# Kernel optimization log

Hardware: AMD Instinct MI355X
Metric: run time of the kernel (lower is better)

## Reference

```python
"""One inference step of a single-layer hybrid decoder trunk: a Griffin-style parallel-branch mixer block
with sandwich RMSNorm and adaLN conditioning, run on a prompt group and a sample group that share weights.

Branches (all read the same normalised, conditioned input h):
  A: chunked causal gMLP spatial gating, u * (tril(W_s) v_norm + b), 8 channel groups x 128 ch, chunks of 128.
  B: causal dilated sliding-window attention (LongNet mixture). Pattern g in (128,1),(512,4),(2048,16) uses
     8 heads of dim 64. Head slot j of each pattern attends the positions at distances 0, d, 2d, ..., window,
     with keys gathered by stride. The three slot-j outputs are combined, weighted by their softmax
     denominators. NoPE.
Each branch is gated by SiLU(own gate path), projected to D_MODEL, merged by per-channel sigmoid gates from h,
then passed through one output projection.

Inputs:
  x_prompt (BATCH, SEQ, D_MODEL), x_sample (DEC_BATCH, DEC_SEQ, D_MODEL)
  cache_kv_w128  (DEPTH, DEC_BATCH, min(128, PAST_LEN), 2, 8, 64)   last K/V rows of pattern (128,1)
  cache_kv_w512  (DEPTH, DEC_BATCH, min(512, PAST_LEN), 2, 8, 64)   pattern (512,4)
  cache_kv_w2048 (DEPTH, DEC_BATCH, min(2048, PAST_LEN), 2, 8, 64)  pattern (2048,16)
  c_prompt (BATCH, D_MODEL), c_sample (DEC_BATCH, D_MODEL), then the weights.
Outputs (tuple):
  y_prompt (BATCH, SEQ, D_MODEL), y_sample (DEC_BATCH, DEC_SEQ, D_MODEL),
  kv_w128_prompt (DEPTH, BATCH, min(128,SEQ), 2, 8, 64), kv_w512_prompt (DEPTH, BATCH, min(512,SEQ), 2, 8, 64),
  kv_w2048_prompt (DEPTH, BATCH, min(2048,SEQ), 2, 8, 64),
  kv_w128_sample (DEPTH, DEC_BATCH, DEC_SEQ, 2, 8, 64), kv_w512_sample (same), kv_w2048_sample (same),
  v_chunk_sample (DEPTH, DEC_BATCH, DEC_SEQ, 1024): normalised v rows of the newly opened gMLP chunk.
"""
import jax, jax.numpy as jnp
from jax import lax
import numpy as np

D_MODEL = 1024
BATCH = 8
SEQ = 2048
DEPTH = 1
DEC_BATCH = 32
DEC_SEQ = 8
PAST_LEN = 16384

CHUNK = 128
A_WIDTH = D_MODEL
A_GROUPS = 8
A_GROUP_DIM = A_WIDTH // A_GROUPS
HEAD_DIM = 64
B_SLOTS = 8
DILATED_PAIRS = ((128, 1), (512, 4), (2048, 16))
N_GROUPS_B = len(DILATED_PAIRS)
B_QKV = N_GROUPS_B * B_SLOTS * HEAD_DIM
B_OUT = B_SLOTS * HEAD_DIM
N_BRANCH = 2
IN_SIZES = (A_WIDTH, A_WIDTH, A_WIDTH, B_QKV, B_QKV, B_QKV, B_OUT, N_BRANCH * D_MODEL)
D_IN = sum(IN_SIZES)
SPLIT_IDX = tuple(int(i) for i in np.cumsum(IN_SIZES)[:-1])
EPS = 1e-6
NEG = -1e30


def _rmsnorm(x, g):
    x32 = x.astype(jnp.float32)
    y = x32 * lax.rsqrt(jnp.mean(x32 * x32, axis=-1, keepdims=True) + EPS)
    return (y * g.astype(jnp.float32)).astype(x.dtype)


def _layernorm(x, g, b):
    x32 = x.astype(jnp.float32)
    mu = jnp.mean(x32, axis=-1, keepdims=True)
    var = jnp.mean(jnp.square(x32 - mu), axis=-1, keepdims=True)
    y = (x32 - mu) * lax.rsqrt(var + EPS)
    return (y * g.astype(jnp.float32) + b.astype(jnp.float32)).astype(x.dtype)


def _dilated_prompt(q, k, v, window, dilation):
    """Causal dilated window attention over a full sequence.
    q, k, v: (B, S, H, Dh). Positions t = m*d + r are split into d strided subsequences. In each one the
    pattern becomes a causal band of n_back = window/d previous keys plus self. This band is computed with
    blocks of n_back queries attending their own block and the previous one.
    Returns unnormalised acc (B,S,H,Dh), running max m (B,S,H), denominator l (B,S,H)."""
    b, s, h, dh = q.shape
    n_back = window // dilation
    blk = n_back
    L = s // dilation
    nb = -(-L // blk)
    lp = nb * blk

    def to_phase(a):
        return a.reshape(b, L, dilation, h, dh).transpose(0, 2, 1, 3, 4)

    qp = jnp.pad(to_phase(q), ((0, 0), (0, 0), (0, lp - L), (0, 0), (0, 0)))
    pad_kv = ((0, 0), (0, 0), (blk, lp - L), (0, 0), (0, 0))
    kp = jnp.pad(to_phase(k), pad_kv)
    vp = jnp.pad(to_phase(v), pad_kv)

    def two_blocks(a):
        prev = a[:, :, :lp].reshape(b, dilation, nb, blk, h, dh)
        cur = a[:, :, blk:].reshape(b, dilation, nb, blk, h, dh)
        return jnp.concatenate([prev, cur], axis=3)

    kb, vb = two_blocks(kp), two_blocks(vp)
    qb = qp.reshape(b, dilation, nb, blk, h, dh)
    scores = jnp.einsum("bdnqhc,bdnkhc->bdnhqk", qb, kb).astype(jnp.float32) * (HEAD_DIM ** -0.5)
    qi = np.arange(lp).reshape(nb, blk, 1)
    ki = (np.arange(nb)[:, None, None] - 1) * blk + np.arange(2 * blk)[None, None, :]
    dist = qi - ki
    mask = (dist >= 0) & (dist <= n_back) & (ki >= 0)
    scores = jnp.where(mask[None, None, :, None], scores, NEG)
    m = jnp.max(scores, axis=-1)
    p = jnp.exp(scores - m[..., None])
    l = jnp.sum(p, axis=-1)
    acc = jnp.einsum("bdnhqk,bdnkhc->bdnqhc", p, vb.astype(jnp.float32))
    acc = acc.reshape(b, dilation, lp, h, dh)[:, :, :L].transpose(0, 2, 1, 3, 4).reshape(b, s, h, dh)

    def stat_back(a):
        a = a.transpose(0, 1, 2, 4, 3).reshape(b, dilation, lp, h)[:, :, :L]
        return a.transpose(0, 2, 1, 3).reshape(b, s, h)

    return acc, stat_back(m), stat_back(l)


def _dilated_sample(q, k, v, kv_cache, window, dilation):
    """New tokens read the window buffer plus themselves. Keys are gathered by stride.
    q, k, v: (Bd, T, H, Dh); kv_cache: (Bd, Lw, 2, H, Dh)."""
    lw = kv_cache.shape[1]
    t = q.shape[1]
    n_keys = window // dilation + 1
    k_all = jnp.concatenate([kv_cache[:, :, 0], k], axis=1)
    v_all = jnp.concatenate([kv_cache[:, :, 1], v], axis=1)
    idx = lw + np.arange(t)[:, None] - dilation * np.arange(n_keys)[None, :]
    valid = idx >= 0
    idx = np.maximum(idx, 0)
    kg = k_all[:, idx]
    vg = v_all[:, idx]
    scores = jnp.einsum("bthc,btkhc->bthk", q, kg).astype(jnp.float32) * (HEAD_DIM ** -0.5)
    scores = jnp.where(valid[None, :, None, :], scores, NEG)
    m = jnp.max(scores, axis=-1)
    p = jnp.exp(scores - m[..., None])
    l = jnp.sum(p, axis=-1)
    acc = jnp.einsum("bthk,btkhc->bthc", p, vg.astype(jnp.float32))
    return acc, m, l


def _layer(x, c, kv_caches, w_cond, b_cond, g_pre, w_in, ln_v_g, ln_v_b,
           w_spatial, b_spatial, w_proj_a, w_proj_b, w_out, g_post):
    bsz, s, _ = x.shape
    mod = jax.nn.silu(c) @ w_cond + b_cond
    shift, scale, gate = jnp.split(mod, 3, axis=-1)
    h = _rmsnorm(x, g_pre) * (1 + scale[:, None, :]) + shift[:, None, :]
    proj = h @ w_in
    u_a, v_a, z_a, q, k, v, z_b, gate_logits = jnp.split(proj, SPLIT_IDX, axis=-1)

    v_n = _layernorm(v_a, ln_v_g, ln_v_b)
    causal = np.tril(np.ones((CHUNK, CHUNK), dtype=bool))
    w_sp = jnp.where(causal[None], w_spatial, 0)
    if kv_caches is None:
        vg = v_n.reshape(bsz, s // CHUNK, CHUNK, A_GROUPS, A_GROUP_DIM)
        zs = jnp.einsum("gts,bnsgc->bntgc", w_sp, vg) + b_spatial.T[None, None, :, :, None]
    else:
        vg = v_n.reshape(bsz, s, A_GROUPS, A_GROUP_DIM)
        zs = jnp.einsum("gts,bsgc->btgc", w_sp[:, :s, :s], vg) + b_spatial[:, :s].T[None, :, :, None]
    y_a = u_a * zs.reshape(bsz, s, A_WIDTH) * jax.nn.silu(z_a)

    q = q.reshape(bsz, s, N_GROUPS_B, B_SLOTS, HEAD_DIM)
    k = k.reshape(bsz, s, N_GROUPS_B, B_SLOTS, HEAD_DIM)
    v = v.reshape(bsz, s, N_GROUPS_B, B_SLOTS, HEAD_DIM)
    accs, ms, ls, kv_rows = [], [], [], []
    for gi, (window, dilation) in enumerate(DILATED_PAIRS):
        qg, kg, vg_ = q[:, :, gi], k[:, :, gi], v[:, :, gi]
        if kv_caches is None:
            acc, m, l = _dilated_prompt(qg, kg, vg_, window, dilation)
            kv_rows.append(jnp.stack([kg, vg_], axis=2)[:, s - min(window, s):])
        else:
            acc, m, l = _dilated_sample(qg, kg, vg_, kv_caches[gi], window, dilation)
            kv_rows.append(jnp.stack([kg, vg_], axis=2))
        accs.append(acc)
        ms.append(m)
        ls.append(l)
    ms = jnp.stack(ms)
    m_all = jnp.max(ms, axis=0)
    wts = jnp.exp(ms - m_all)
    den = jnp.sum(wts * jnp.stack(ls), axis=0)
    attn = jnp.sum(wts[..., None] * jnp.stack(accs), axis=0) / den[..., None]
    y_b = attn.reshape(bsz, s, B_OUT).astype(x.dtype) * jax.nn.silu(z_b)

    g_a, g_b = jnp.split(jax.nn.sigmoid(gate_logits), 2, axis=-1)
    merged = g_a * (y_a @ w_proj_a) + g_b * (y_b @ w_proj_b)
    out = merged @ w_out
    x_new = x + gate[:, None, :] * _rmsnorm(out, g_post)
    return x_new, kv_rows, v_n


def setup_inputs(seed: int = 0) -> dict:
    key = jax.random.key(seed)
    ks = jax.random.split(key, 24)
    f32 = jnp.float32

    def nrm(k_, shape, scale=1.0):
        return jax.random.normal(k_, shape, f32) * scale

    def cache_shape(window):
        return (DEPTH, DEC_BATCH, min(window, PAST_LEN), 2, B_SLOTS, HEAD_DIM)

    return {
        "x_prompt": nrm(ks[0], (BATCH, SEQ, D_MODEL)),
        "x_sample": nrm(ks[1], (DEC_BATCH, DEC_SEQ, D_MODEL)),
        "cache_kv_w128": nrm(ks[2], cache_shape(DILATED_PAIRS[0][0])),
        "cache_kv_w512": nrm(ks[3], cache_shape(DILATED_PAIRS[1][0])),
        "cache_kv_w2048": nrm(ks[4], cache_shape(DILATED_PAIRS[2][0])),
        "c_prompt": nrm(ks[5], (BATCH, D_MODEL)),
        "c_sample": nrm(ks[6], (DEC_BATCH, D_MODEL)),
        "w_cond": nrm(ks[7], (DEPTH, D_MODEL, 3 * D_MODEL), D_MODEL ** -0.5),
        "b_cond": nrm(ks[8], (DEPTH, 3 * D_MODEL), 0.02),
        "g_pre": 1.0 + nrm(ks[9], (DEPTH, D_MODEL), 0.02),
        "w_in": nrm(ks[10], (DEPTH, D_MODEL, D_IN), D_MODEL ** -0.5),
        "ln_v_g": 1.0 + nrm(ks[11], (DEPTH, A_WIDTH), 0.02),
        "ln_v_b": nrm(ks[12], (DEPTH, A_WIDTH), 0.02),
        "w_spatial": nrm(ks[13], (DEPTH, A_GROUPS, CHUNK, CHUNK), CHUNK ** -0.5),
        "b_spatial": 1.0 + nrm(ks[14], (DEPTH, A_GROUPS, CHUNK), 0.02),
        "w_proj_a": nrm(ks[15], (DEPTH, A_WIDTH, D_MODEL), A_WIDTH ** -0.5),
        "w_proj_b": nrm(ks[16], (DEPTH, B_OUT, D_MODEL), B_OUT ** -0.5),
        "w_out": nrm(ks[17], (DEPTH, D_MODEL, D_MODEL), D_MODEL ** -0.5),
        "g_post": 1.0 + nrm(ks[18], (DEPTH, D_MODEL), 0.02),
    }


def reference(x_prompt, x_sample, cache_kv_w128, cache_kv_w512, cache_kv_w2048, c_prompt, c_sample,
              w_cond, b_cond, g_pre, w_in, ln_v_g, ln_v_b, w_spatial, b_spatial,
              w_proj_a, w_proj_b, w_out, g_post):
    caches = (cache_kv_w128, cache_kv_w512, cache_kv_w2048)
    y_p, y_s = x_prompt, x_sample
    kv_p = [[] for _ in DILATED_PAIRS]
    kv_s = [[] for _ in DILATED_PAIRS]
    v_rows = []
    for layer in range(DEPTH):
        params = (w_cond[layer], b_cond[layer], g_pre[layer], w_in[layer], ln_v_g[layer], ln_v_b[layer],
                  w_spatial[layer], b_spatial[layer], w_proj_a[layer], w_proj_b[layer], w_out[layer],
                  g_post[layer])
        y_p, rows_p, _ = _layer(y_p, c_prompt, None, *params)
        layer_caches = (caches[0][layer], caches[1][layer], caches[2][layer])
        y_s, rows_s, v_n_s = _layer(y_s, c_sample, layer_caches, *params)
        for gi in range(N_GROUPS_B):
            kv_p[gi].append(rows_p[gi])
            kv_s[gi].append(rows_s[gi])
        v_rows.append(v_n_s)
    return (y_p, y_s,
            jnp.stack(kv_p[0]), jnp.stack(kv_p[1]), jnp.stack(kv_p[2]),
            jnp.stack(kv_s[0]), jnp.stack(kv_s[1]), jnp.stack(kv_s[2]),
            jnp.stack(v_rows))
```

## Files before the change

### kernel.hip

```cpp
#include <hip/hip_runtime.h>
#include <hip/hip_cooperative_groups.h>
#include <cstdio>
#include <cstdint>
namespace cg = cooperative_groups;
namespace pg8 {
#define PG8_LAS __attribute__((address_space(3)))
typedef unsigned short bf16_t;
typedef short bf16x8 __attribute__((ext_vector_type(8)));
typedef float f32x4 __attribute__((ext_vector_type(4)));
typedef unsigned u32x4 __attribute__((ext_vector_type(4)));
constexpr int BM = 256, BK = 64, HALF = 128, HTB = HALF * BK * 2  , STAGE_BYTES = 8 * HTB, NXCD = 8, WGM = 8;

__host__ __device__ __forceinline__ int lds_byte(int r, int c) { const int st = (r >> 4) * 2 + (c >> 5), rr = r & 15, cc = c & 31, ob = rr * 64 + cc * 2; return st * 1024 + (ob ^ (((ob >> 9) & 1) << 5)); }
__host__ __device__ __forceinline__ void stage_rc(int b, int& R, int& C) { const int st = b / 1024, sb = b % 1024, swz = sb ^ (((sb >> 9) & 1) << 5); R = (st >> 1) * 16 + swz / 64; C = (st & 1) * 32 + (swz % 64) / 2; }
__host__ __device__ __forceinline__ int perm32(int rho) { const int n = rho >> 4, i = rho & 15; return 8 * (i >> 2) + 4 * n + (i & 3); }

struct Unit { int pm, pn; };
struct Gemm { const bf16_t* A; const bf16_t* Bt; int M, N, K; };

struct StaticOrder {
    int nM, nN, nwg, G, c;
    __host__ __device__ void init(int M, int N, int G_, int c_) { nM = M / BM; nN = N / BM; nwg = nM * nN; G = G_; c = c_; }
    __host__ __device__ bool next(int i, Unit& u) const {
        const long L = (long)i * G + c; if (L >= nwg) return false;
        int wgid = (int)L; { const int q = nwg / NXCD, r = nwg % NXCD, xcd = wgid % NXCD, off = wgid / NXCD; wgid = (xcd < r ? xcd * (q + 1) : r * (q + 1) + (xcd - r) * q) + off; }
        const int nig = WGM * nN, gid = wgid / nig, fm = gid * WGM, gsz = (nM - fm) < WGM ? (nM - fm) : WGM;
        u.pm = fm + ((wgid % nig) % gsz); u.pn = (wgid % nig) / gsz; return true;
    }
    __device__ __forceinline__ void a_ready(const Unit&) const {}
    __device__ __forceinline__ void done(const Unit&) const {}
};
__device__ __forceinline__ unsigned cvt_pk_bf16(float lo, float hi) { unsigned r; asm volatile("v_cvt_pk_bf16_f32 %0, %1, %2" : "=v"(r) : "v"(lo), "v"(hi)); return r; }
typedef float f32x2 __attribute__((ext_vector_type(2)));
template <class Epi, class Sched, bool ALIGN_EPI = false, bool SP2 = false>
__device__ __forceinline__ void gemm_phase(PG8_LAS unsigned char* lds, const Gemm g, const Sched& S, const Epi& E) {
    const int tid = threadIdx.x, wid = __builtin_amdgcn_readfirstlane(tid >> 6), lane = tid & 63, wr = wid >> 2, wc = wid & 3, fr = lane & 15, fq = lane >> 4;
    const int K = g.K, nt = K / BK;
    unsigned voffA[2], voffB[2];
#pragma unroll
    for (int i = 0; i < 2; ++i) { int R, C; stage_rc(tid * 16 + i * 8192, R, C); const int Rb = Epi::PERM ? ((R & ~31) + perm32(R & 31)) : R;
        voffA[i] = (unsigned)(R * K + C) * 2u; voffB[i] = (unsigned)(Rb * K + C) * 2u; }
    const size_t kstep = (size_t)(BK * 2);
    const size_t hstep = (size_t)HALF * K * 2;
    const size_t tstep = 2 * hstep;
    const unsigned ldsw = (unsigned)wid * 1024u;
    const int aoff = lds_byte(wr * 64 + fr, fq * 8), boff = lds_byte(wc * 32 + fr, fq * 8);
#define PG8_SA(b, h) (((b) * 2 + (h)) * HTB)
#define PG8_SB(b, h) ((4 + (b) * 2 + (h)) * HTB)
#define PG8_STAGE(bufoff, gbase, voff) do { _Pragma("unroll") for (int _i = 0; _i < 2; ++_i) \
        __builtin_amdgcn_global_load_lds((const unsigned*)((const char*)(gbase) + (voff)[_i]), (PG8_LAS unsigned*)(lds + (bufoff) + ldsw + _i * 8192), 16, 0, 0); } while (0)
#define PG8_LDA(dst, b, h) do { _Pragma("unroll") for (int m = 0; m < 4; ++m) _Pragma("unroll") for (int k = 0; k < 2; ++k) dst[m][k] = *(const PG8_LAS bf16x8*)(lds + PG8_SA(b, h) + aoff + m * 2048 + k * 1024); } while (0)
#define PG8_LDB(dst, b, h) do { _Pragma("unroll") for (int n = 0; n < 2; ++n) _Pragma("unroll") for (int k = 0; k < 2; ++k) dst[n][k] = *(const PG8_LAS bf16x8*)(lds + PG8_SB(b, h) + boff + n * 2048 + k * 1024); } while (0)
#define PG8_MMA(ai, bj, At, Bt) do { __builtin_amdgcn_s_setprio(1); _Pragma("unroll") for (int m = 0; m < 4; ++m) _Pragma("unroll") for (int n = 0; n < 2; ++n) _Pragma("unroll") for (int k = 0; k < 2; ++k) \
        acc[ai][bj][m][n] = __builtin_amdgcn_mfma_f32_16x16x32_bf16(Bt[n][k], At[m][k], acc[ai][bj][m][n], 0, 0, 0); __builtin_amdgcn_s_setprio(0); } while (0)
#define PG8_WAIT_V(n) asm volatile("s_waitcnt vmcnt(" #n ")" ::: "memory")
#define PG8_WAIT_L(n) asm volatile("s_waitcnt lgkmcnt(" #n ")" ::: "memory")
#define PG8_BAR __builtin_amdgcn_s_barrier()
#define PG8_SCHED __builtin_amdgcn_sched_barrier(0)
    Unit cur, nxt; int ui = 0;
    if (!S.next(0, cur)) return;
    f32x4 acc[2][2][4][2];
#pragma unroll
    for (int a = 0; a < 2; ++a)
#pragma unroll
        for (int b = 0; b < 2; ++b)
#pragma unroll
            for (int m = 0; m < 4; ++m)
#pragma unroll
                for (int n = 0; n < 2; ++n) acc[a][b][m][n] = (f32x4){0.f, 0.f, 0.f, 0.f};
    bf16x8 At[4][2], B0[2][2], B1[2][2];
    const char* cA = (const char*)g.A + (size_t)cur.pm * tstep; const char* cB = (const char*)g.Bt + (size_t)cur.pn * tstep;
    S.a_ready(cur);
    if constexpr (SP2) {
        PG8_STAGE(PG8_SB(0, 0), cB, voffB); PG8_STAGE(PG8_SB(0, 1), cB + hstep, voffB); PG8_STAGE(PG8_SA(0, 0), cA, voffA); PG8_STAGE(PG8_SA(0, 1), cA + hstep, voffA);
        if (wr == 1) PG8_BAR;
        PG8_WAIT_V(2); PG8_BAR;
        PG8_STAGE(PG8_SB(1, 0), cB + kstep, voffB); PG8_STAGE(PG8_SA(1, 0), cA + kstep, voffA); PG8_STAGE(PG8_SB(1, 1), cB + hstep + kstep, voffB);
        PG8_WAIT_V(6); PG8_BAR;
    } else {
        PG8_STAGE(PG8_SB(0, 0), cB, voffB); PG8_STAGE(PG8_SA(0, 0), cA, voffA); PG8_STAGE(PG8_SB(0, 1), cB + hstep, voffB); PG8_STAGE(PG8_SA(0, 1), cA + hstep, voffA);
        if (wr == 1) PG8_BAR;
        PG8_WAIT_V(4); PG8_BAR;
        PG8_STAGE(PG8_SB(1, 0), cB + kstep, voffB); PG8_STAGE(PG8_SA(1, 0), cA + kstep, voffA); PG8_STAGE(PG8_SB(1, 1), cB + hstep + kstep, voffB);
        PG8_WAIT_V(6); PG8_BAR;
    }
    for (;;) {
        const bool has_next = S.next(ui + 1, nxt);
        const char* nA = has_next ? (const char*)g.A + (size_t)nxt.pm * tstep : cA; const char* nB = has_next ? (const char*)g.Bt + (size_t)nxt.pn * tstep : cB;
        for (int t = 0; t < nt; t += 2) {
            const bool last = (t == nt - 2);
            const char* a1 = cA + (size_t)(t + 1) * kstep;
            const char* a2 = last ? nA : cA + (size_t)(t + 2) * kstep; const char* b2 = last ? nB : cB + (size_t)(t + 2) * kstep;
            const char* a3 = a2 + kstep; const char* b3 = b2 + kstep;
            if (last && has_next) S.a_ready(nxt);
            if constexpr (SP2) {
            PG8_LDB(B0, 0, 0); PG8_LDB(B1, 0, 1); PG8_SCHED; PG8_LDA(At, 0, 0); PG8_STAGE(PG8_SA(1, 1), a1 + hstep, voffA);
            PG8_WAIT_V(8); PG8_WAIT_L(0); PG8_BAR; PG8_MMA(0, 0, At, B0); PG8_MMA(0, 1, At, B1); PG8_BAR; PG8_SCHED;
            PG8_LDA(At, 0, 1); PG8_STAGE(PG8_SB(0, 0), b2, voffB); PG8_STAGE(PG8_SB(0, 1), b2 + hstep, voffB); PG8_STAGE(PG8_SA(0, 0), a2, voffA);
            PG8_WAIT_V(8); PG8_WAIT_L(0); PG8_BAR; PG8_MMA(1, 0, At, B0); PG8_MMA(1, 1, At, B1); PG8_BAR; PG8_SCHED;
            PG8_LDB(B0, 1, 0); PG8_LDB(B1, 1, 1); PG8_SCHED; PG8_LDA(At, 1, 0); PG8_STAGE(PG8_SA(0, 1), a2 + hstep, voffA);
            PG8_WAIT_V(8); PG8_WAIT_L(0); PG8_BAR; PG8_MMA(0, 0, At, B0); PG8_MMA(0, 1, At, B1); PG8_BAR; PG8_SCHED;
            PG8_LDA(At, 1, 1); PG8_STAGE(PG8_SB(1, 0), b3, voffB); PG8_STAGE(PG8_SB(1, 1), b3 + hstep, voffB); PG8_STAGE(PG8_SA(1, 0), a3, voffA);
            PG8_WAIT_V(8); PG8_WAIT_L(0); PG8_BAR; PG8_MMA(1, 0, At, B0); PG8_MMA(1, 1, At, B1); PG8_BAR; PG8_SCHED;
            } else {
            PG8_LDB(B0, 0, 0); PG8_SCHED; PG8_LDA(At, 0, 0); PG8_STAGE(PG8_SA(1, 1), a1 + hstep, voffA);
            PG8_WAIT_L(8); PG8_BAR; PG8_WAIT_L(0); PG8_MMA(0, 0, At, B0); PG8_BAR; PG8_SCHED;
            PG8_LDB(B1, 0, 1); PG8_STAGE(PG8_SB(0, 0), b2, voffB);
            PG8_BAR; PG8_WAIT_L(0); PG8_MMA(0, 1, At, B1); PG8_BAR;
            PG8_LDA(At, 0, 1); PG8_STAGE(PG8_SA(0, 0), a2, voffA);
            PG8_BAR; PG8_WAIT_L(0); PG8_MMA(1, 0, At, B0); PG8_BAR; PG8_SCHED;
            PG8_STAGE(PG8_SB(0, 1), b2 + hstep, voffB);
            PG8_WAIT_V(6); PG8_BAR; PG8_MMA(1, 1, At, B1); PG8_BAR;
            PG8_LDB(B0, 1, 0); PG8_SCHED; PG8_LDA(At, 1, 0); PG8_STAGE(PG8_SA(0, 1), a2 + hstep, voffA);
            PG8_WAIT_L(8); PG8_BAR; PG8_WAIT_L(0); PG8_MMA(0, 0, At, B0); PG8_BAR; PG8_SCHED;
            PG8_LDB(B1, 1, 1); PG8_STAGE(PG8_SB(1, 0), b3, voffB);
            PG8_BAR; PG8_WAIT_L(0); PG8_MMA(0, 1, At, B1); PG8_BAR;
            PG8_LDA(At, 1, 1); PG8_STAGE(PG8_SA(1, 0), a3, voffA);
            PG8_BAR; PG8_WAIT_L(0); PG8_MMA(1, 0, At, B0); PG8_BAR; PG8_SCHED;
            PG8_STAGE(PG8_SB(1, 1), b3 + hstep, voffB);
            PG8_WAIT_V(6); PG8_BAR; PG8_MMA(1, 1, At, B1); PG8_BAR;
            }
        }
        if constexpr (ALIGN_EPI) { if (wr == 0) PG8_BAR; }
        if constexpr (!Epi::AFTER_DRAIN) { E(acc, cur, wr, wc, fr, fq); S.done(cur); }
        if (!has_next) break;
#pragma unroll
        for (int a = 0; a < 2; ++a)
#pragma unroll
            for (int b = 0; b < 2; ++b)
#pragma unroll
                for (int m = 0; m < 4; ++m)
#pragma unroll
                    for (int n = 0; n < 2; ++n) acc[a][b][m][n] = (f32x4){0.f, 0.f, 0.f, 0.f};
        cur = nxt; cA = nA; cB = nB; ++ui;
        if constexpr (ALIGN_EPI) { if (wr == 1) PG8_BAR; }
    }
    PG8_WAIT_V(0);
    if constexpr (!ALIGN_EPI) { if (wr == 0) PG8_BAR; }
    PG8_BAR;
    if constexpr (Epi::AFTER_DRAIN) { E.fused(acc, cur, wr, wc, fr, fq, lds, wid, lane); S.done(cur); }
#undef PG8_SA
#undef PG8_SB
#undef PG8_STAGE
#undef PG8_LDA
#undef PG8_LDB
#undef PG8_MMA
#undef PG8_WAIT_V
#undef PG8_WAIT_L
#undef PG8_BAR
#undef PG8_SCHED
}
}

#define GAS __attribute__((address_space(1)))
#define LAS __attribute__((address_space(3)))
typedef unsigned short bf16;
typedef unsigned v4u __attribute__((ext_vector_type(4)));
typedef unsigned v2u __attribute__((ext_vector_type(2)));
typedef float f32x4 __attribute__((ext_vector_type(4)));
typedef float f32x2 __attribute__((ext_vector_type(2)));
typedef short bf16x8 __attribute__((ext_vector_type(8)));

constexpr int NWAVES = 8, NTHR = 512;
constexpr int DM = 1024, NBP = 8, SEQ = 2048, NBS = 32, TS = 8;
constexpr int MP = NBP * SEQ, MS = NBS * TS, MT = MP + MS;
constexpr int DIN = 10240;
constexpr int C_U = 0, C_V = 1024, C_Z = 2048, C_Q = 3072, C_K = 4608, C_VV = 6144, C_ZB = 7680, C_GA = 8192, C_GB = 9216;
constexpr float EPS = 1e-6f;
constexpr size_t O_Y = 0, O_KVP0 = (size_t)MT * DM, O_KVP1 = O_KVP0 + (size_t)8 * 128 * 1024, O_KVP2 = O_KVP1 + (size_t)8 * 512 * 1024,
                 O_KVS0 = O_KVP2 + (size_t)8 * 2048 * 1024, O_KVS1 = O_KVS0 + 262144, O_KVS2 = O_KVS1 + 262144, O_VCH = O_KVS2 + 262144, O_END = O_VCH + 262144;
constexpr size_t MiB = 1u << 20;
constexpr size_t WS_WIN = 2 * MiB, WS_WPA = 22 * MiB, WS_WPB = 24 * MiB, WS_WOUT = 25 * MiB, WS_MOD = 27 * MiB, WS_VST = 29 * MiB, WS_ML = 32 * MiB,
                 WS_H = 36 * MiB, WS_YA = 70 * MiB, WS_YB = 104 * MiB, WS_MRG = 122 * MiB, WS_O3 = 156 * MiB, WS_PART = 206 * MiB, WS_OUT = 272 * MiB,
                 WS_PROJ = 340 * MiB, WS_END = 672 * MiB;
static_assert(WS_PROJ + (size_t)MT * DIN * 2 <= WS_END, "ws map");
constexpr int LDS_BYTES = 147456;

#define LDS_WAIT() asm volatile("s_waitcnt lgkmcnt(0)" ::: "memory")
__device__ __forceinline__ unsigned f2bf(float f) { unsigned u = __builtin_bit_cast(unsigned, f); return (u + 0x7fffu + ((u >> 16) & 1u)) >> 16; }
typedef __bf16 bf16x2_t __attribute__((ext_vector_type(2)));
__device__ __forceinline__ unsigned pk2(float lo, float hi) { const f32x2 v = {lo, hi}; return __builtin_bit_cast(unsigned, __builtin_convertvector(v, bf16x2_t)); }
__device__ __forceinline__ float bflo(unsigned w) { return __builtin_bit_cast(float, w << 16); }
__device__ __forceinline__ float bfhi(unsigned w) { return __builtin_bit_cast(float, w & 0xffff0000u); }
__device__ __forceinline__ float bf2f(bf16 h) { return __builtin_bit_cast(float, (unsigned)h << 16); }
__device__ __forceinline__ float sigm(float x) { return 1.f / (1.f + __expf(-x)); }
__device__ __forceinline__ float silu(float x) { return x / (1.f + __expf(-x)); }
__device__ __forceinline__ float wave_sum(float v) {
#pragma unroll
    for (int o = 1; o < 64; o <<= 1) v += __shfl_xor(v, o);
    return v;
}
__device__ __forceinline__ float wave_max(float v) {
#pragma unroll
    for (int o = 1; o < 64; o <<= 1) v = fmaxf(v, __shfl_xor(v, o));
    return v;
}
__device__ __forceinline__ float rdlane(float v, int l) { return __builtin_bit_cast(float, __builtin_amdgcn_readlane(__builtin_bit_cast(int, v), l)); }

#define XB_TMO      128
#define XB_XCNT(j)  (256  + 64 * (j))
#define XB_XSUB(j)  (1280 + 64 * (j))
#define XB_XGEN(j)  (2304 + 64 * (j))
#define XB_TOP      3328
#define XB_TOPGEN   3392
#define XCD_BAR_WORDS 3456
#define XB_SPIN_CAP (1u << 18)

__device__ __forceinline__ unsigned xb_ld(unsigned* p)              { return __hip_atomic_load(p, __ATOMIC_RELAXED, __HIP_MEMORY_SCOPE_AGENT); }
__device__ __forceinline__ unsigned xb_add(unsigned* p, unsigned v) { return __hip_atomic_fetch_add(p, v, __ATOMIC_RELAXED, __HIP_MEMORY_SCOPE_AGENT); }
__device__ __forceinline__ unsigned xb_xcc_id() { return (unsigned)__builtin_amdgcn_s_getreg((3 << 11) | 20) & 0xFu; }
#define XB_SPIN(cond, bar) do { unsigned _sp = 0; while (cond) { __builtin_amdgcn_s_sleep(1); \
    if ((++_sp & 255u) == 0u) { if (xb_ld(&(bar)[XB_TMO])) break; if (_sp > XB_SPIN_CAP) { atomicAdd(&(bar)[XB_TMO], 1u); break; } } } } while (0)

struct XcdBarrier {
    unsigned* bar; unsigned x;
    volatile LAS unsigned* st;
};

__device__ __forceinline__ XcdBarrier xcd_barrier_post(unsigned* bar, volatile LAS unsigned* st) {
    XcdBarrier b; b.bar = bar; b.x = xb_xcc_id(); b.st = st;
    if (threadIdx.x == 0) (void)xb_add(&bar[XB_XCNT(b.x)], 1u);
    return b;
}
__device__ __forceinline__ void xcd_barrier_complete(unsigned* bar, unsigned x, unsigned& nloc, unsigned& nx) {
    const unsigned G = gridDim.x * gridDim.y * gridDim.z;
    unsigned sum, cnt, mine, sp = 0u;
    for (;;) {
        sum = 0u; cnt = 0u; mine = 0u;
#pragma unroll
        for (unsigned j = 0; j < 16; ++j) { const unsigned c = xb_ld(&bar[XB_XCNT(j)]); sum += c; cnt += (c > 0u) ? 1u : 0u; mine = (j == x) ? c : mine; }
        if (sum == G) break;
        __builtin_amdgcn_s_sleep(1);
        if ((++sp & 255u) == 0u) { if (xb_ld(&bar[XB_TMO])) break; if (sp > XB_SPIN_CAP) { atomicAdd(&bar[XB_TMO], 1u); break; } }
    }
    nloc = mine > 0u ? mine : 1u; nx = cnt > 0u ? cnt : 1u;
}

__device__ __forceinline__ void xcd_barrier(const XcdBarrier& b) {
    asm volatile("s_waitcnt vmcnt(0)" ::: "memory");
    __syncthreads();
    if (threadIdx.x == 0) {
        unsigned* bar = b.bar;
        __builtin_amdgcn_s_waitcnt(0);
        unsigned nloc = b.st[0], nx = b.st[1];
        if (nloc == 0u) { xcd_barrier_complete(bar, b.x, nloc, nx); b.st[0] = nloc; b.st[1] = nx; }
        const unsigned old = xb_add(&bar[XB_XSUB(b.x)], 1u);
        const unsigned gen = old / nloc;
        if (old + 1u == (gen + 1u) * nloc) {
            __builtin_amdgcn_fence(__ATOMIC_RELEASE, "agent");
            asm volatile("s_waitcnt vmcnt(0)" ::: "memory");
            const unsigned og = xb_add(&bar[XB_TOP], 1u);
            const unsigned tg = og / nx;
            if (og + 1u == (tg + 1u) * nx) xb_add(&bar[XB_TOPGEN], 1u);
            else XB_SPIN(xb_ld(&bar[XB_TOPGEN]) == tg, bar);
            __builtin_amdgcn_fence(__ATOMIC_ACQUIRE, "agent");
            xb_add(&bar[XB_XGEN(b.x)], 1u);
            asm volatile("s_waitcnt vmcnt(0)" ::: "memory");
        } else {
            XB_SPIN(xb_ld(&bar[XB_XGEN(b.x)]) == gen, bar);
            __builtin_amdgcn_fence(__ATOMIC_ACQUIRE, "agent");
            asm volatile("s_waitcnt vmcnt(0)" ::: "memory");
        }
    }
    __syncthreads();
}

namespace pg8 {
struct EpiProj {
    static constexpr bool PERM = true, AFTER_DRAIN = false;
    bf16_t* P; float* out; float* vst;
    __device__ __forceinline__ void operator()(const f32x4 (&acc)[2][2][4][2], const Unit& u, int wr, int wc, int fr, int fq) const {
        const int row0 = u.pm * BM + wr * 64 + fr;
        const int colt = u.pn * BM + wc * 32 + 8 * fq;
#pragma unroll
        for (int ai = 0; ai < 2; ++ai)
#pragma unroll
            for (int m = 0; m < 4; ++m) { bf16_t* rowp = P + (size_t)(row0 + ai * HALF + m * 16) * DIN + colt;
#pragma unroll
                for (int bj = 0; bj < 2; ++bj) { const f32x4 v0 = acc[ai][bj][m][0], v1 = acc[ai][bj][m][1];
                    u32x4 w; w.x = cvt_pk_bf16(v0[0], v0[1]); w.y = cvt_pk_bf16(v0[2], v0[3]); w.z = cvt_pk_bf16(v1[0], v1[1]); w.w = cvt_pk_bf16(v1[2], v1[3]);
                    *(u32x4*)(rowp + bj * HALF) = w; } }
        if (u.pn >= 4 && u.pn < 8) {
#pragma unroll
            for (int ai = 0; ai < 2; ++ai)
#pragma unroll
                for (int m = 0; m < 4; ++m) { float s = 0.f, q = 0.f;
#pragma unroll
                    for (int bj = 0; bj < 2; ++bj)
#pragma unroll
                        for (int n = 0; n < 2; ++n) { const f32x4 x = acc[ai][bj][m][n]; s += (x[0] + x[1]) + (x[2] + x[3]); q += (x[0] * x[0] + x[1] * x[1]) + (x[2] * x[2] + x[3] * x[3]); }
                    s += __shfl_xor(s, 16); s += __shfl_xor(s, 32); q += __shfl_xor(q, 16); q += __shfl_xor(q, 32);
                    if (fq == 0) { float* d = vst + ((size_t)(row0 + ai * HALF + m * 16) * 16 + (u.pn - 4) * 4 + wc) * 2; *(f32x2*)d = (f32x2){s, q}; } }
        }
        if (u.pn >= 18 && u.pn < 30) {
            const int kv = u.pn >= 24 ? 1 : 0; const int t = u.pn - 18 - 6 * kv; const int g = t >> 1, half = t & 1;
            const int dcol = kv * 512 + half * 256 + wc * 32 + 8 * fq;
            const int R = g == 0 ? 128 : (g == 1 ? 512 : 2048);
            const size_t obp = g == 0 ? O_KVP0 : (g == 1 ? O_KVP1 : O_KVP2), obs = g == 0 ? O_KVS0 : (g == 1 ? O_KVS1 : O_KVS2);
#pragma unroll
            for (int ai = 0; ai < 2; ++ai)
#pragma unroll
                for (int m = 0; m < 4; ++m) { const int row = row0 + ai * HALF + m * 16; float* base = nullptr;
                    if (row < MP) { const int b = row >> 11, s = row & 2047, r = s - (2048 - R); if (r >= 0) base = out + obp + (size_t)(b * R + r) * 1024 + dcol; }
                    else base = out + obs + (size_t)(row - MP) * 1024 + dcol;
                    if (base) {
#pragma unroll
                        for (int bj = 0; bj < 2; ++bj)
#pragma unroll
                            for (int n = 0; n < 2; ++n) *(f32x4*)(base + bj * HALF + 4 * n) = acc[ai][bj][m][n]; } }
        }
    }
};
struct EpiGateA {
    static constexpr bool PERM = true, AFTER_DRAIN = false;
    const bf16_t* P; bf16_t* part;
    __device__ __forceinline__ void operator()(const f32x4 (&acc)[2][2][4][2], const Unit& u, int wr, int wc, int fr, int fq) const {
        const int row0 = u.pm * BM + wr * 64 + fr; const int colt = u.pn * BM + wc * 32 + 8 * fq;
#pragma unroll
        for (int ai = 0; ai < 2; ++ai)
#pragma unroll
            for (int m = 0; m < 4; ++m) { const size_t row = (size_t)(row0 + ai * HALF + m * 16); const bf16_t* gp = P + row * DIN + C_GA + colt; bf16_t* pp = part + row * DM + colt;
#pragma unroll
                for (int bj = 0; bj < 2; ++bj) { const u32x4 gw = *(const u32x4*)(gp + bj * HALF); const f32x4 a0 = acc[ai][bj][m][0], a1 = acc[ai][bj][m][1];
                    f32x4 o0, o1; o0[0] = a0[0] * sigm(bflo(gw.x)); o0[1] = a0[1] * sigm(bfhi(gw.x)); o0[2] = a0[2] * sigm(bflo(gw.y)); o0[3] = a0[3] * sigm(bfhi(gw.y));
                    o1[0] = a1[0] * sigm(bflo(gw.z)); o1[1] = a1[1] * sigm(bfhi(gw.z)); o1[2] = a1[2] * sigm(bflo(gw.w)); o1[3] = a1[3] * sigm(bfhi(gw.w));
                    u32x4 w; w.x = cvt_pk_bf16(o0[0], o0[1]); w.y = cvt_pk_bf16(o0[2], o0[3]); w.z = cvt_pk_bf16(o1[0], o1[1]); w.w = cvt_pk_bf16(o1[2], o1[3]);
                    *(u32x4*)(pp + bj * HALF) = w; } }
    }
};
struct EpiGateB {
    static constexpr bool PERM = true, AFTER_DRAIN = false;
    const bf16_t* P; const bf16_t* part; bf16_t* mrg;
    __device__ __forceinline__ void operator()(const f32x4 (&acc)[2][2][4][2], const Unit& u, int wr, int wc, int fr, int fq) const {
        const int row0 = u.pm * BM + wr * 64 + fr; const int colt = u.pn * BM + wc * 32 + 8 * fq;
#pragma unroll
        for (int ai = 0; ai < 2; ++ai)
#pragma unroll
            for (int m = 0; m < 4; ++m) { const size_t row = (size_t)(row0 + ai * HALF + m * 16); const bf16_t* gp = P + row * DIN + C_GB + colt; const bf16_t* pp = part + row * DM + colt;
#pragma unroll
                for (int bj = 0; bj < 2; ++bj) { const u32x4 gw = *(const u32x4*)(gp + bj * HALF); const f32x4 a0 = acc[ai][bj][m][0], a1 = acc[ai][bj][m][1];
                    const u32x4 pw = *(const u32x4*)(pp + bj * HALF);
                    const f32x4 p0 = (f32x4){bflo(pw.x), bfhi(pw.x), bflo(pw.y), bfhi(pw.y)}, p1 = (f32x4){bflo(pw.z), bfhi(pw.z), bflo(pw.w), bfhi(pw.w)};
                    f32x4 o0, o1; o0[0] = p0[0] + a0[0] * sigm(bflo(gw.x)); o0[1] = p0[1] + a0[1] * sigm(bfhi(gw.x)); o0[2] = p0[2] + a0[2] * sigm(bflo(gw.y)); o0[3] = p0[3] + a0[3] * sigm(bfhi(gw.y));
                    o1[0] = p1[0] + a1[0] * sigm(bflo(gw.z)); o1[1] = p1[1] + a1[1] * sigm(bfhi(gw.z)); o1[2] = p1[2] + a1[2] * sigm(bflo(gw.w)); o1[3] = p1[3] + a1[3] * sigm(bfhi(gw.w));
                    u32x4 w; w.x = cvt_pk_bf16(o0[0], o0[1]); w.y = cvt_pk_bf16(o0[2], o0[3]); w.z = cvt_pk_bf16(o1[0], o1[1]); w.w = cvt_pk_bf16(o1[2], o1[3]);
                    *(u32x4*)(mrg + row * DM + colt + bj * HALF) = w; } }
    }
};
struct EpiF32 {
    static constexpr bool PERM = true, AFTER_DRAIN = false;
    bf16_t* O;
    __device__ __forceinline__ void operator()(const f32x4 (&acc)[2][2][4][2], const Unit& u, int wr, int wc, int fr, int fq) const {
        const int row0 = u.pm * BM + wr * 64 + fr; const int colt = u.pn * BM + wc * 32 + 8 * fq;
#pragma unroll
        for (int ai = 0; ai < 2; ++ai)
#pragma unroll
            for (int m = 0; m < 4; ++m) { bf16_t* pp = O + (size_t)(row0 + ai * HALF + m * 16) * DM + colt;
#pragma unroll
                for (int bj = 0; bj < 2; ++bj) { const f32x4 v0 = acc[ai][bj][m][0], v1 = acc[ai][bj][m][1];
                    u32x4 w; w.x = cvt_pk_bf16(v0[0], v0[1]); w.y = cvt_pk_bf16(v0[2], v0[3]); w.z = cvt_pk_bf16(v1[0], v1[1]); w.w = cvt_pk_bf16(v1[2], v1[3]);
                    *(u32x4*)(pp + bj * HALF) = w; } }
    }
};
}

__device__ __forceinline__ void p0_transpose_item(const float* W, int K, int N, bf16* WT, int row_off, LAS float* scr, int item, int lane) {
    const int nblk = N / 32, kb = item / nblk, nb = item % nblk, k0 = 64 * kb, n0 = 32 * nb;
#pragma unroll
    for (int i = 0; i < 32; ++i) { const int kk = 2 * i + (lane >> 5); scr[kk * 33 + (lane & 31)] = W[(size_t)(k0 + kk) * N + n0 + (lane & 31)]; }
    LDS_WAIT(); asm volatile("" ::: "memory");
    const int c = lane & 7;
#pragma unroll
    for (int j = 0; j < 4; ++j) { const int n = (lane >> 3) + 8 * j; const LAS float* s = scr + (8 * c) * 33 + n;
        v4u o; o.x = pk2(s[0 * 33], s[1 * 33]); o.y = pk2(s[2 * 33], s[3 * 33]); o.z = pk2(s[4 * 33], s[5 * 33]); o.w = pk2(s[6 * 33], s[7 * 33]);
        *(GAS v4u*)(WT + (size_t)(row_off + n0 + n) * K + k0 + 8 * c) = o; }
    LDS_WAIT(); asm volatile("" ::: "memory");
}
__device__ __forceinline__ void mod_task(int task, const float* cp, const float* cs, const float* Wc, const float* bc, float* MODP, LAS unsigned char* lds, int tid, int wave, int lane) {
    const int chunk = task >> 2, kq = task & 3;
    const int k0 = kq * 256 + wave * 32;
    float sc[40], acc[40];
#pragma unroll
    for (int r = 0; r < 40; ++r) { const float* crow = (r < 8) ? cp + r * 1024 : cs + (r - 8) * 1024; sc[r] = silu(crow[k0 + (lane & 31)]); acc[r] = 0.f; }
    const float* wp = Wc + (size_t)k0 * 3072 + chunk * 64 + lane;
#pragma unroll 8
    for (int kk = 0; kk < 32; ++kk) { const float wv = wp[(size_t)kk * 3072];
#pragma unroll
        for (int r = 0; r < 40; ++r) acc[r] += rdlane(sc[r], kk) * wv; }
    LAS float* red = (LAS float*)lds;
#pragma unroll
    for (int r = 0; r < 40; ++r) red[(wave * 40 + r) * 64 + lane] = acc[r];
    __syncthreads();
    for (int idx = tid; idx < 2560; idx += NTHR) { const int r = idx >> 6, cl = idx & 63; float s = 0.f;
#pragma unroll
        for (int w = 0; w < 8; ++w) s += red[(w * 40 + r) * 64 + cl];
        if (kq == 0) s += bc[chunk * 64 + cl];
        MODP[((size_t)kq * 40 + r) * 3072 + chunk * 64 + cl] = s; }
    __syncthreads();
}

typedef short s16x4 __attribute__((ext_vector_type(4)));
__device__ __forceinline__ s16x4 lds_tr(const LAS bf16* p) { return __builtin_bit_cast(s16x4, __builtin_amdgcn_ds_read_tr16_b64_v4i16((LAS s16x4*)p)); }
__device__ __forceinline__ void att_decode(int idx, int& g, int& b, int& h, int& d, int& n, int& r) {
    g = idx >> 10; int rem = idx & 1023; b = rem >> 7; rem &= 127; h = rem >> 4; const int sub = rem & 15;
    if (g == 0) { d = 1; n = sub; r = 0; } else if (g == 1) { d = 4; r = sub >> 2; n = sub & 3; } else { d = 16; r = sub; n = 0; }
}
__device__ __forceinline__ void att_prefetch(int idx, const bf16* PROJ, int tid, int wave, int lane, v4u (&kk)[4], v4u (&vv)[4], bf16x8& Q0, bf16x8& Q1) {
    int g, b, h, d, n, r; att_decode(idx, g, b, h, d, n, r);
    const int key = tid >> 1, half = tid & 1; const int m = 128 * (n - 1) + key;
    if (m >= 0) { const size_t row = (size_t)b * 2048 + (size_t)d * m + r; const bf16* src = PROJ + row * DIN + g * 512 + h * 64 + half * 32;
#pragma unroll
        for (int c = 0; c < 4; ++c) { kk[c] = *(const v4u*)(src + C_K + 8 * c); vv[c] = *(const v4u*)(src + C_VV + 8 * c); } }
    else {
#pragma unroll
        for (int c = 0; c < 4; ++c) { kk[c] = (v4u){0u, 0u, 0u, 0u}; vv[c] = (v4u){0u, 0u, 0u, 0u}; } }
    const int fr = lane & 15, fq = lane >> 4; const int i = 16 * wave + fr;
    const size_t rowq = (size_t)b * 2048 + (size_t)d * (128 * n + i) + r;
    const bf16* qsrc = PROJ + rowq * DIN + C_Q + g * 512 + h * 64 + 8 * fq;
    Q0 = *(const bf16x8*)qsrc; Q1 = *(const bf16x8*)(qsrc + 32);
}
__device__ __forceinline__ void att_compute(int idx, bf16* O3, float* ML, LAS unsigned char* lds, int wave, int lane, const bf16x8 Q0, const bf16x8 Q1) {
    int g, b, h, d, n, r; att_decode(idx, g, b, h, d, n, r);
    const LAS bf16* Ks = (const LAS bf16*)lds;
    const LAS bf16* Vs = (const LAS bf16*)(lds + 36864);
    const int fr = lane & 15, fq = lane >> 4;
    const int i = 16 * wave + fr;
    const size_t rowq = (size_t)b * 2048 + (size_t)d * (128 * n + i) + r;
    const int start = wave & ~1; const int lo = (n == 0) ? 8 : start;
    f32x4 S[10]; float mx = -1e30f;
#pragma unroll
    for (int p = 0; p < 10; ++p) { const int tile = start + p;
        if (tile >= lo) {
            const LAS bf16* kp = Ks + (tile * 16 + fr) * 72 + 8 * fq;
            const bf16x8 K0 = *(const LAS bf16x8*)kp, K1 = *(const LAS bf16x8*)(kp + 32);
            f32x4 s = (f32x4){0.f, 0.f, 0.f, 0.f};
            s = __builtin_amdgcn_mfma_f32_16x16x32_bf16(K0, Q0, s, 0, 0, 0); s = __builtin_amdgcn_mfma_f32_16x16x32_bf16(K1, Q1, s, 0, 0, 0);
#pragma unroll
            for (int e = 0; e < 4; ++e) { const int j = tile * 16 + 4 * fq + e; const bool valid = (j >= i) && (j <= i + 128); s[e] = valid ? s[e] * 0.125f : -1e30f; mx = fmaxf(mx, s[e]); }
            S[p] = s;
        } else S[p] = (f32x4){-1e30f, -1e30f, -1e30f, -1e30f};
    }
    mx = fmaxf(mx, __shfl_xor(mx, 16)); mx = fmaxf(mx, __shfl_xor(mx, 32));
    float l = 0.f;
#pragma unroll
    for (int p = 0; p < 10; ++p)
#pragma unroll
        for (int e = 0; e < 4; ++e) { const float ex = __expf(S[p][e] - mx); S[p][e] = ex; l += ex; }
    l += __shfl_xor(l, 16); l += __shfl_xor(l, 32);
    f32x4 O[4];
#pragma unroll
    for (int dt = 0; dt < 4; ++dt) O[dt] = (f32x4){0.f, 0.f, 0.f, 0.f};
#pragma unroll
    for (int pp = 0; pp < 5; ++pp) {
        if (start + 2 * pp >= lo) {
            v4u pw; pw.x = pk2(S[2 * pp][0], S[2 * pp][1]); pw.y = pk2(S[2 * pp][2], S[2 * pp][3]); pw.z = pk2(S[2 * pp + 1][0], S[2 * pp + 1][1]); pw.w = pk2(S[2 * pp + 1][2], S[2 * pp + 1][3]);
            const bf16x8 Pf = __builtin_bit_cast(bf16x8, pw);
            const LAS bf16* vbase = Vs + ((start + 2 * pp) * 16 + 4 * fq + (fr >> 2)) * 72 + 4 * (fr & 3);
#pragma unroll
            for (int dt = 0; dt < 4; ++dt) { const s16x4 va = lds_tr(vbase + 16 * dt), vb = lds_tr(vbase + 16 * 72 + 16 * dt);
                const bf16x8 Vf = (bf16x8){va[0], va[1], va[2], va[3], vb[0], vb[1], vb[2], vb[3]};
                O[dt] = __builtin_amdgcn_mfma_f32_16x16x32_bf16(Vf, Pf, O[dt], 0, 0, 0); }
        }
    }
    const float inv = 1.f / l;
    bf16* op = O3 + ((size_t)g * MT + rowq) * 512 + h * 64 + 4 * fq;
#pragma unroll
    for (int dt = 0; dt < 4; ++dt) { v2u w; w.x = pk2(O[dt][0] * inv, O[dt][1] * inv); w.y = pk2(O[dt][2] * inv, O[dt][3] * inv); *(v2u*)(op + 16 * dt) = w; }
    if (fq == 0) { float* mp = ML + (((size_t)g * MT + rowq) * 8 + h) * 2; *(f32x2*)mp = (f32x2){mx, l}; }
}

__device__ __forceinline__ void gmlp_item(int idx, const bf16* PROJ, const float* VST, const float* Wsp, const float* bsp, const float* lng, const float* lnb, bf16* YA,
                                          LAS unsigned char* lds, int tid, int wave, int lane) {
    const int ci = idx >> 3, g = idx & 7; const int row0 = ci * 128;
    LAS bf16* VN = (LAS bf16*)lds;
    LAS bf16* WS = (LAS bf16*)(lds + 34816);
    const int s = tid >> 2, cp = tid & 3;
    const int fr = lane & 15, fq = lane >> 4;
    const int t = 16 * wave + fr;
    const f32x4 st0 = ((const f32x4*)(VST + (size_t)(row0 + s) * 32))[2 * cp], st1 = ((const f32x4*)(VST + (size_t)(row0 + s) * 32))[2 * cp + 1];
    const bf16* vp = PROJ + (size_t)(row0 + s) * DIN + C_V + g * 128 + cp * 32;
    v4u vraw[4];
#pragma unroll
    for (int c = 0; c < 4; ++c) vraw[c] = *(const v4u*)(vp + 8 * c);
    const float* wp = Wsp + ((size_t)g * 128 + s) * 128 + cp * 32;
    f32x4 wv[8];
#pragma unroll
    for (int c = 0; c < 8; ++c) wv[c] = ((const f32x4*)wp)[c];
    const size_t rowt = (size_t)row0 + t;
    const bf16* up = PROJ + rowt * DIN + g * 128 + 4 * fq;
    v2u uu[8], zz[8];
#pragma unroll
    for (int ct = 0; ct < 8; ++ct) { uu[ct] = *(const v2u*)(up + C_U + 16 * ct); zz[ct] = *(const v2u*)(up + C_Z + 16 * ct); }
    const float bs = bsp[g * 128 + t];
    float sm = (st0[0] + st0[2]) + (st1[0] + st1[2]), sq = (st0[1] + st0[3]) + (st1[1] + st1[3]);
    sm += __shfl_xor(sm, 1); sm += __shfl_xor(sm, 2); sq += __shfl_xor(sq, 1); sq += __shfl_xor(sq, 2);
    const float mu = sm * (1.f / 1024.f); const float rstd = rsqrtf(sq * (1.f / 1024.f) - mu * mu + EPS);
#pragma unroll
    for (int c = 0; c < 4; ++c) { const f32x4 a = wv[2 * c], b2 = wv[2 * c + 1]; const int s0 = cp * 32 + 8 * c;
        float v[8] = {a[0], a[1], a[2], a[3], b2[0], b2[1], b2[2], b2[3]};
#pragma unroll
        for (int e = 0; e < 8; ++e) v[e] = (s0 + e <= s) ? v[e] : 0.f;
        v4u w; w.x = pk2(v[0], v[1]); w.y = pk2(v[2], v[3]); w.z = pk2(v[4], v[5]); w.w = pk2(v[6], v[7]);
        *(LAS v4u*)(WS + s * 136 + s0) = w; }
#pragma unroll
    for (int c = 0; c < 4; ++c) { const v4u raw = vraw[c]; const int ch = g * 128 + cp * 32 + 8 * c;
        const f32x4 g0 = *(const f32x4*)(lng + ch), g1 = *(const f32x4*)(lng + ch + 4), b0 = *(const f32x4*)(lnb + ch), b1 = *(const f32x4*)(lnb + ch + 4);
        v4u w;
        w.x = pk2((bflo(raw.x) - mu) * rstd * g0[0] + b0[0], (bfhi(raw.x) - mu) * rstd * g0[1] + b0[1]);
        w.y = pk2((bflo(raw.y) - mu) * rstd * g0[2] + b0[2], (bfhi(raw.y) - mu) * rstd * g0[3] + b0[3]);
        w.z = pk2((bflo(raw.z) - mu) * rstd * g1[0] + b1[0], (bfhi(raw.z) - mu) * rstd * g1[1] + b1[1]);
        w.w = pk2((bflo(raw.w) - mu) * rstd * g1[2] + b1[2], (bfhi(raw.w) - mu) * rstd * g1[3] + b1[3]);
        *(LAS v4u*)(VN + s * 136 + cp * 32 + 8 * c) = w; }
    __syncthreads();
    const int nks = (wave >> 1) + 1;
    f32x4 acc[8];
#pragma unroll
    for (int ct = 0; ct < 8; ++ct) acc[ct] = (f32x4){0.f, 0.f, 0.f, 0.f};
#pragma unroll
    for (int ks = 0; ks < 4; ++ks) {
        if (ks < nks) { const bf16x8 Wf = *(const LAS bf16x8*)(WS + t * 136 + 32 * ks + 8 * fq);
            const LAS bf16* vb = VN + (32 * ks + 8 * fq + (fr >> 2)) * 136 + 4 * (fr & 3);
#pragma unroll
            for (int ct = 0; ct < 8; ++ct) { const s16x4 va = lds_tr(vb + 16 * ct), vb2 = lds_tr(vb + 4 * 136 + 16 * ct);
                const bf16x8 Vf = (bf16x8){va[0], va[1], va[2], va[3], vb2[0], vb2[1], vb2[2], vb2[3]};
                acc[ct] = __builtin_amdgcn_mfma_f32_16x16x32_bf16(Vf, Wf, acc[ct], 0, 0, 0); } }
    }
    bf16* yp = YA + rowt * DM + g * 128 + 4 * fq;
#pragma unroll
    for (int ct = 0; ct < 8; ++ct) {
        const float y0 = bflo(uu[ct].x) * (acc[ct][0] + bs) * silu(bflo(zz[ct].x)), y1 = bfhi(uu[ct].x) * (acc[ct][1] + bs) * silu(bfhi(zz[ct].x));
        const float y2 = bflo(uu[ct].y) * (acc[ct][2] + bs) * silu(bflo(zz[ct].y)), y3 = bfhi(uu[ct].y) * (acc[ct][3] + bs) * silu(bfhi(zz[ct].y));
        v2u w; w.x = pk2(y0, y1); w.y = pk2(y2, y3); *(v2u*)(yp + 16 * ct) = w; }
    __syncthreads();
}

__device__ __forceinline__ void gmlp_sample_item(int b, const bf16* PROJ, const float* VST, const float* Wsp, const float* bsp, const float* lng, const float* lnb, bf16* YA, float* out,
                                                 LAS unsigned char* lds, int tid, int wave, int lane) {
    const int r0 = MP + b * 8;
    LAS float* st = (LAS float*)lds;
    if (tid < 8) { const float* p = VST + (size_t)(r0 + tid) * 32; float s = 0.f, q = 0.f;
#pragma unroll
        for (int k = 0; k < 8; ++k) { const f32x4 a = ((const f32x4*)p)[k]; s += a[0] + a[2]; q += a[1] + a[3]; }
        const float mu = s * (1.f / 1024.f); const float var = q * (1.f / 1024.f) - mu * mu; st[2 * tid] = mu; st[2 * tid + 1] = rsqrtf(var + EPS); }
    __syncthreads();
    const int ch = 2 * tid, g = wave;
    const float lg0 = lng[ch], lg1 = lng[ch + 1], lb0 = lnb[ch], lb1 = lnb[ch + 1];
    float vn0[8], vn1[8];
#pragma unroll
    for (int s = 0; s < 8; ++s) { const unsigned raw = *(const unsigned*)(PROJ + (size_t)(r0 + s) * DIN + C_V + ch); const float mu = st[2 * s], rstd = st[2 * s + 1];
        vn0[s] = (bflo(raw) - mu) * rstd * lg0 + lb0; vn1[s] = (bfhi(raw) - mu) * rstd * lg1 + lb1;
        *(f32x2*)(out + O_VCH + (size_t)(b * 8 + s) * 1024 + ch) = (f32x2){vn0[s], vn1[s]}; }
#pragma unroll
    for (int t = 0; t < 8; ++t) { float z0 = bsp[g * 128 + t], z1 = z0;
#pragma unroll
        for (int s = 0; s < 8; ++s) if (s <= t) { const float w = Wsp[((size_t)g * 128 + t) * 128 + s]; z0 += w * vn0[s]; z1 += w * vn1[s]; }
        const unsigned uu = *(const unsigned*)(PROJ + (size_t)(r0 + t) * DIN + C_U + ch), zz = *(const unsigned*)(PROJ + (size_t)(r0 + t) * DIN + C_Z + ch);
        *(unsigned*)(YA + (size_t)(r0 + t) * DM + ch) = pk2(bflo(uu) * z0 * silu(bflo(zz)), bfhi(uu) * z1 * silu(bfhi(zz))); }
    __syncthreads();
}

__device__ __forceinline__ f32x4 sa_load(const bf16* PROJ, const float* cache, int b, int lw, int ix, int pcol, int ccol, bool maybe_new) {
    if (maybe_new && ix >= lw) { const v2u raw = *(const v2u*)(PROJ + (size_t)(MP + b * 8 + ix - lw) * DIN + pcol); return (f32x4){bflo(raw.x), bfhi(raw.x), bflo(raw.y), bfhi(raw.y)}; }
    const int ic = ix < lw ? ix : lw - 1;
    return *(const f32x4*)(cache + (size_t)ic * 1024 + ccol);
}
__device__ __forceinline__ void attn_sample_item(int idx, const bf16* PROJ, const float* c128, const float* c512, const float* c2048, bf16* O3, float* ML, int wave, int lane) {
    const int b = idx / 24; const int rem = idx - b * 24; const int g = rem >> 3, t = rem & 7; const int h = wave;
    const int lw = g == 0 ? 128 : (g == 1 ? 512 : 2048), d = g == 0 ? 1 : (g == 1 ? 4 : 16);
    const float* cache = (g == 0 ? c128 : (g == 1 ? c512 : c2048)) + (size_t)b * lw * 1024;
    const size_t rq = (size_t)MP + b * 8 + t;
    const int ks = lane >> 4, dq = lane & 15;
    const int hc = g * 512 + h * 64 + 4 * dq;
    const v2u qraw = *(const v2u*)(PROJ + rq * DIN + C_Q + hc);
    const float q0 = bflo(qraw.x) * 0.125f, q1 = bfhi(qraw.x) * 0.125f, q2 = bflo(qraw.y) * 0.125f, q3 = bfhi(qraw.y) * 0.125f;
    const float* kbase = cache + h * 64;
    const unsigned lo4 = 4u * (unsigned)dq;
    constexpr int NVA = 8;
    const int ixb = lw + t - d * ks;
    f32x4 kk[33], va[NVA];
#pragma unroll
    for (int it = 0; it < 33; ++it) { int ix = (it < 32 || ks == 0) ? ixb - 4 * d * it : lw + t - 128 * d; ix = ix < lw ? ix : lw - 1; kk[it] = *(const f32x4*)(kbase + ((unsigned)ix * 1024u + lo4)); }
#pragma unroll
    for (int it = 0; it < NVA; ++it) { int ix = ixb - 4 * d * it; ix = ix < lw ? ix : lw - 1; va[it] = *(const f32x4*)(kbase + ((unsigned)ix * 1024u + 512u + lo4)); }
#pragma unroll
    for (int it = 0; it < 2; ++it) { const int ix = ixb - 4 * d * it;
        if (ix >= lw) { const bf16* pr = PROJ + (size_t)(MP + b * 8 + ix - lw) * DIN + hc; const v2u rk = *(const v2u*)(pr + C_K), rv = *(const v2u*)(pr + C_VV);
            kk[it] = (f32x4){bflo(rk.x), bfhi(rk.x), bflo(rk.y), bfhi(rk.y)}; va[it] = (f32x4){bflo(rv.x), bfhi(rv.x), bflo(rv.y), bfhi(rv.y)}; } }
    float s[33]; float mx = -1e30f;
#pragma unroll
    for (int it = 0; it < 33; ++it) {
        float a = (kk[it][0] * q0 + kk[it][1] * q1) + (kk[it][2] * q2 + kk[it][3] * q3);
        a += __shfl_xor(a, 1); a += __shfl_xor(a, 2); a += __shfl_xor(a, 4); a += __shfl_xor(a, 8);
        s[it] = ((it < 32) || (ks == 0)) ? a : -1e30f; mx = fmaxf(mx, s[it]);
    }
    __builtin_amdgcn_sched_barrier(0);
    f32x4 vb[33 - NVA];
#pragma unroll
    for (int it = NVA; it < 33; ++it) { int ix = (it < 32 || ks == 0) ? ixb - 4 * d * it : lw + t - 128 * d; vb[it - NVA] = *(const f32x4*)(kbase + ((unsigned)ix * 1024u + 512u + lo4)); }
    mx = fmaxf(mx, __shfl_xor(mx, 16)); mx = fmaxf(mx, __shfl_xor(mx, 32));
    float l = 0.f;
#pragma unroll
    for (int it = 0; it < 33; ++it) { s[it] = __expf(s[it] - mx); l += s[it]; }
    l += __shfl_xor(l, 16); l += __shfl_xor(l, 32);
    f32x4 o = (f32x4){0.f, 0.f, 0.f, 0.f};
#pragma unroll
    for (int it = 0; it < NVA; ++it) o += va[it] * s[it];
#pragma unroll
    for (int it = NVA; it < 33; ++it) o += vb[it - NVA] * s[it];
#pragma unroll
    for (int e = 0; e < 4; ++e) { o[e] += __shfl_xor(o[e], 16); o[e] += __shfl_xor(o[e], 32); }
    const float inv = 1.f / l;
    if (ks == 0) { v2u w; w.x = pk2(o[0] * inv, o[1] * inv); w.y = pk2(o[2] * inv, o[3] * inv); *(v2u*)(O3 + ((size_t)g * MT + rq) * 512 + h * 64 + 4 * dq) = w; }
    if (lane == 0) { float* mp = ML + (((size_t)g * MT + rq) * 8 + h) * 2; mp[0] = mx; mp[1] = l; }
}

template <int MW, int NT>
__device__ __forceinline__ void sg_mma(f32x4 (&acc)[MW][NT], const bf16* A, const bf16* Bt, int K, int lane) {
    const int fr = lane & 15, fq = lane >> 4;
    const bf16* ap = A + (size_t)fr * K + 8 * fq; const bf16* bp = Bt + (size_t)fr * K + 8 * fq;
    constexpr int UNR = (MW * NT == 1) ? 16 : 4;
#pragma unroll UNR
    for (int ks = 0; ks < K / 32; ++ks) {
        bf16x8 a[MW], b[NT];
#pragma unroll
        for (int mi = 0; mi < MW; ++mi) a[mi] = *(const bf16x8*)(ap + (size_t)mi * 16 * K + 32 * ks);
#pragma unroll
        for (int ni = 0; ni < NT; ++ni) b[ni] = *(const bf16x8*)(bp + (size_t)ni * 16 * K + 32 * ks);
#pragma unroll
        for (int mi = 0; mi < MW; ++mi)
#pragma unroll
            for (int ni = 0; ni < NT; ++ni) acc[mi][ni] = __builtin_amdgcn_mfma_f32_16x16x32_bf16(b[ni], a[mi], acc[mi][ni], 0, 0, 0);
    }
}
__device__ __forceinline__ void sg_proj_task(int ts, const bf16* H, const bf16* WIN_T, bf16* PROJ, float* out, float* VST, int wave, int lane) {
    const int fr = lane & 15, fq = lane >> 4; const int n0 = 64 * ts; const int r0 = MP + 32 * wave;
    f32x4 acc[2][4];
#pragma unroll
    for (int mi = 0; mi < 2; ++mi)
#pragma unroll
        for (int ni = 0; ni < 4; ++ni) acc[mi][ni] = (f32x4){0.f, 0.f, 0.f, 0.f};
    sg_mma<2, 4>(acc, H + (size_t)r0 * DM, WIN_T + (size_t)n0 * DM, DM, lane);
#pragma unroll
    for (int mi = 0; mi < 2; ++mi) { const int row = r0 + 16 * mi + fr;
#pragma unroll
        for (int ni = 0; ni < 4; ++ni) { const int col = n0 + 16 * ni + 4 * fq; const f32x4 v = acc[mi][ni];
            v2u w; w.x = pk2(v[0], v[1]); w.y = pk2(v[2], v[3]); *(v2u*)(PROJ + (size_t)row * DIN + col) = w;
            if (col >= C_K && col < C_ZB) { const int kv = col >= C_VV ? 1 : 0; const int cc = col - (kv ? C_VV : C_K); const int g = cc >> 9, hc = cc & 511;
                const size_t obs = g == 0 ? O_KVS0 : (g == 1 ? O_KVS1 : O_KVS2);
                *(f32x4*)(out + obs + (size_t)(row - MP) * 1024 + kv * 512 + hc) = v; } }
        if (n0 >= C_V && n0 < C_Z) { float s = 0.f, q = 0.f;
#pragma unroll
            for (int ni = 0; ni < 4; ++ni) { const f32x4 x = acc[mi][ni]; s += (x[0] + x[1]) + (x[2] + x[3]); q += (x[0] * x[0] + x[1] * x[1]) + (x[2] * x[2] + x[3] * x[3]); }
            s += __shfl_xor(s, 16); s += __shfl_xor(s, 32); q += __shfl_xor(q, 16); q += __shfl_xor(q, 32);
            if (fq == 0) *(f32x2*)(VST + ((size_t)row * 16 + ((n0 - C_V) >> 6)) * 2) = (f32x2){s, q}; } }
}
__device__ __forceinline__ void sg_merge_task(int ts, const bf16* YA, const bf16* YB, const bf16* WPA_T, const bf16* WPB_T, const bf16* PROJ, bf16* MRG, int wave, int lane) {
    const int fr = lane & 15, fq = lane >> 4; const int n0 = 16 * (ts & 63); const int r0 = MP + 128 * (ts >> 6) + 16 * wave;
    f32x4 aa[1][1], ab[1][1]; aa[0][0] = (f32x4){0.f, 0.f, 0.f, 0.f}; ab[0][0] = (f32x4){0.f, 0.f, 0.f, 0.f};
    sg_mma<1, 1>(aa, YA + (size_t)r0 * DM, WPA_T + (size_t)n0 * DM, DM, lane);
    sg_mma<1, 1>(ab, YB + (size_t)r0 * 512, WPB_T + (size_t)n0 * 512, 512, lane);
    const size_t row = (size_t)r0 + fr; const int col = n0 + 4 * fq;
    const v2u ga = *(const v2u*)(PROJ + row * DIN + C_GA + col), gb = *(const v2u*)(PROJ + row * DIN + C_GB + col);
    const float m0 = aa[0][0][0] * sigm(bflo(ga.x)) + ab[0][0][0] * sigm(bflo(gb.x)), m1 = aa[0][0][1] * sigm(bfhi(ga.x)) + ab[0][0][1] * sigm(bfhi(gb.x));
    const float m2 = aa[0][0][2] * sigm(bflo(ga.y)) + ab[0][0][2] * sigm(bflo(gb.y)), m3 = aa[0][0][3] * sigm(bfhi(ga.y)) + ab[0][0][3] * sigm(bfhi(gb.y));
    v2u w; w.x = pk2(m0, m1); w.y = pk2(m2, m3); *(v2u*)(MRG + row * DM + col) = w;
}
__device__ __forceinline__ void sg_out_task(int ts, const bf16* MRG, const bf16* WOUT_T, bf16* OUTB, int wave, int lane) {
    const int fr = lane & 15, fq = lane >> 4; const int n0 = 16 * (ts & 63); const int r0 = MP + 128 * (ts >> 6) + 16 * wave;
    f32x4 aa[1][1]; aa[0][0] = (f32x4){0.f, 0.f, 0.f, 0.f};
    sg_mma<1, 1>(aa, MRG + (size_t)r0 * DM, WOUT_T + (size_t)n0 * DM, DM, lane);
    { v2u w; w.x = pk2(aa[0][0][0], aa[0][0][1]); w.y = pk2(aa[0][0][2], aa[0][0][3]); *(v2u*)(OUTB + ((size_t)r0 + fr) * DM + n0 + 4 * fq) = w; }
}

struct Args { const float* in[19]; float* out; unsigned char* ws; };
__global__ void __launch_bounds__(NTHR, 2) fwd_kernel(Args args) {
    extern __shared__ __attribute__((aligned(16))) unsigned char lds_raw[];
    cg::grid_group grid = cg::this_grid();
    LAS unsigned char* lds = (LAS unsigned char*)lds_raw;
    const int tid = threadIdx.x, lane = tid & 63, wave = __builtin_amdgcn_readfirstlane(tid >> 6);
    const int G = gridDim.x, bx = blockIdx.x;
    const int gw = bx * NWAVES + wave, NGW = G * NWAVES;
    const float* xp = args.in[0]; const float* xs = args.in[1];
    const float* c128 = args.in[2]; const float* c512 = args.in[3]; const float* c2048 = args.in[4];
    const float* cpr = args.in[5]; const float* csm = args.in[6]; const float* wcond = args.in[7]; const float* bcond = args.in[8]; const float* gpre = args.in[9];
    const float* win = args.in[10]; const float* lng = args.in[11]; const float* lnb = args.in[12]; const float* wsp = args.in[13]; const float* bsp = args.in[14];
    const float* wpa = args.in[15]; const float* wpb = args.in[16]; const float* wout = args.in[17]; const float* gpost = args.in[18];
    float* out = args.out; unsigned char* ws = args.ws;
    bf16* WIN_T = (bf16*)(ws + WS_WIN); bf16* WPA_T = (bf16*)(ws + WS_WPA); bf16* WPB_T = (bf16*)(ws + WS_WPB); bf16* WOUT_T = (bf16*)(ws + WS_WOUT);
    float* MOD = (float*)(ws + WS_MOD); float* VST = (float*)(ws + WS_VST); float* ML = (float*)(ws + WS_ML);
    bf16* H = (bf16*)(ws + WS_H); bf16* YA = (bf16*)(ws + WS_YA); bf16* YB = (bf16*)(ws + WS_YB); bf16* MRG = (bf16*)(ws + WS_MRG); bf16* O3 = (bf16*)(ws + WS_O3);
    bf16* PART = (bf16*)(ws + WS_PART); bf16* OUTB = (bf16*)(ws + WS_OUT); bf16* PROJ = (bf16*)(ws + WS_PROJ);

    unsigned* barw = (unsigned*)(ws + 16384);
    volatile LAS unsigned* bst = (volatile LAS unsigned*)(lds + 139264);
    if (tid < 2) bst[tid] = 0u;
    __syncthreads();
    const XcdBarrier xbar = xcd_barrier_post(barw, bst);
    if (args.ws == nullptr) grid.sync();
    if (bx < 192) mod_task(bx, cpr, csm, wcond, bcond, MOD, lds, tid, wave, lane);
    {
        LAS float* scr = (LAS float*)(lds + wave * 16384);
        constexpr int I_IN = (1024 / 64) * (DIN / 32), I_PA = (1024 / 64) * (1024 / 32), I_PB = (512 / 64) * (1024 / 32), I_OUT = I_PA;
        constexpr int NITEMS = I_IN + I_PA + I_PB + I_OUT;
        for (int it = gw; it < NITEMS; it += NGW) {
            int r = it;
            if (r < I_IN) { p0_transpose_item(win, 1024, DIN, WIN_T, 0, scr, r, lane); continue; } r -= I_IN;
            if (r < I_PA) { p0_transpose_item(wpa, 1024, 1024, WPA_T, 0, scr, r, lane); continue; } r -= I_PA;
            if (r < I_PB) { p0_transpose_item(wpb, 512, 1024, WPB_T, 0, scr, r, lane); continue; } r -= I_PB;
            p0_transpose_item(wout, 1024, 1024, WOUT_T, 0, scr, r, lane);
        }
    }
    xcd_barrier(xbar);
    for (int rb = gw; rb < MT / 8; rb += NGW) {
        const int rowb = rb * 8;
        const float* mod = MOD + (rowb < MP ? (rowb >> 11) : 8 + ((rowb - MP) >> 3)) * 3072;
        f32x4 gs[4], sh[4];
#pragma unroll
        for (int j = 0; j < 4; ++j) { const int c = 4 * lane + 256 * j; f32x4 a = (f32x4){0.f, 0.f, 0.f, 0.f}, s2 = (f32x4){1.f, 1.f, 1.f, 1.f};
#pragma unroll
            for (int q = 0; q < 4; ++q) { a += *(const f32x4*)(mod + (size_t)q * 40 * 3072 + c); s2 += *(const f32x4*)(mod + (size_t)q * 40 * 3072 + 1024 + c); }
            sh[j] = a; gs[j] = s2 * *(const f32x4*)(gpre + c); }
        const float* xb = rowb < MP ? xp + (size_t)rowb * DM : xs + (size_t)(rowb - MP) * DM;
#pragma unroll 1
        for (int i0 = 0; i0 < 8; i0 += 4) {
            f32x4 v[4][4];
#pragma unroll
            for (int i = 0; i < 4; ++i)
#pragma unroll
                for (int j = 0; j < 4; ++j) v[i][j] = ((const f32x4*)(xb + (size_t)(i0 + i) * DM))[lane + 64 * j];
#pragma unroll
            for (int i = 0; i < 4; ++i) { float ss = 0.f;
#pragma unroll
                for (int j = 0; j < 4; ++j) ss += (v[i][j][0] * v[i][j][0] + v[i][j][1] * v[i][j][1]) + (v[i][j][2] * v[i][j][2] + v[i][j][3] * v[i][j][3]);
                const float rstd = rsqrtf(wave_sum(ss) * (1.f / DM) + EPS);
#pragma unroll
                for (int j = 0; j < 4; ++j) { const int c = 4 * lane + 256 * j; const f32x4 hh = v[i][j] * rstd * gs[j] + sh[j];
                    v2u w; w.x = pk2(hh[0], hh[1]); w.y = pk2(hh[2], hh[3]); *(v2u*)(H + (size_t)(rowb + i0 + i) * DM + c) = w; } } }
    }
    xcd_barrier(xbar);
    {
        if (bx < 160) sg_proj_task(bx, H, WIN_T, PROJ, out, VST, wave, lane);
        pg8::Gemm gm{H, WIN_T, MP, DIN, DM}; pg8::StaticOrder S; S.init(MP, DIN, G, bx);
        pg8::EpiProj E{PROJ, out, VST};
        pg8::gemm_phase<pg8::EpiProj, pg8::StaticOrder, true, true>(lds, gm, S, E);
    }
    xcd_barrier(xbar);
    {
        constexpr int N_ATT = 3072, N_GM = 1024, N_SA = 768, N_SG = 32;
        const bool sa_first = false;
        if (sa_first) {
            for (int it = bx; it < N_SA; it += G) attn_sample_item(it, PROJ, c128, c512, c2048, O3, ML, wave, lane);
        }
        {
            v4u kA[4], vA[4], kB[4], vB[4]; bf16x8 qA0, qA1, qB0, qB1;
            if (bx < N_ATT) att_prefetch(bx, PROJ, tid, wave, lane, kA, vA, qA0, qA1);
            if (bx + G < N_ATT) att_prefetch(bx + G, PROJ, tid, wave, lane, kB, vB, qB0, qB1);
            const int key = tid >> 1, half = tid & 1;
            LAS bf16* kdst = (LAS bf16*)lds + key * 72 + half * 32; LAS bf16* vdst = (LAS bf16*)(lds + 36864) + key * 72 + half * 32;
            for (int it = bx; it < N_ATT; it += 2 * G) {
                {
#pragma unroll
                    for (int c = 0; c < 4; ++c) { *(LAS v4u*)(kdst + 8 * c) = kA[c]; *(LAS v4u*)(vdst + 8 * c) = vA[c]; }
                    const bf16x8 Qc0 = qA0, Qc1 = qA1;
                    __syncthreads();
                    if (it + 2 * G < N_ATT) att_prefetch(it + 2 * G, PROJ, tid, wave, lane, kA, vA, qA0, qA1);
                    att_compute(it, O3, ML, lds, wave, lane, Qc0, Qc1);
                    __syncthreads();
                }
                if (it + G < N_ATT) {
#pragma unroll
                    for (int c = 0; c < 4; ++c) { *(LAS v4u*)(kdst + 8 * c) = kB[c]; *(LAS v4u*)(vdst + 8 * c) = vB[c]; }
                    const bf16x8 Qc0 = qB0, Qc1 = qB1;
                    __syncthreads();
                    if (it + 3 * G < N_ATT) att_prefetch(it + 3 * G, PROJ, tid, wave, lane, kB, vB, qB0, qB1);
                    att_compute(it + G, O3, ML, lds, wave, lane, Qc0, Qc1);
                    __syncthreads();
                }
            }
        }
        for (int it = bx; it < N_GM; it += G) gmlp_item(it, PROJ, VST, wsp, bsp, lng, lnb, YA, lds, tid, wave, lane);
        if (!sa_first) {
            for (int it = bx; it < N_SA; it += G) attn_sample_item(it, PROJ, c128, c512, c2048, O3, ML, wave, lane);
        }
        for (int it = bx; it < N_SG; it += G) gmlp_sample_item(it, PROJ, VST, wsp, bsp, lng, lnb, YA, out, lds, tid, wave, lane);
    }
    xcd_barrier(xbar);
    for (int row = gw; row < MT; row += NGW) {
        const int head = lane >> 3;
        float mg[3], lg[3];
#pragma unroll
        for (int g = 0; g < 3; ++g) { const f32x2 a = *(const f32x2*)(ML + (((size_t)g * MT + row) * 8 + head) * 2); mg[g] = a[0]; lg[g] = a[1]; }
        const float mm = fmaxf(fmaxf(mg[0], mg[1]), mg[2]);
        float wg[3]; float den = 0.f;
#pragma unroll
        for (int g = 0; g < 3; ++g) { wg[g] = __expf(mg[g] - mm) * lg[g]; den += wg[g]; }
        const float rden = 1.f / den;
        float o[8] = {0.f, 0.f, 0.f, 0.f, 0.f, 0.f, 0.f, 0.f};
#pragma unroll
        for (int g = 0; g < 3; ++g) { const v4u raw = *(const v4u*)(O3 + ((size_t)g * MT + row) * 512 + lane * 8); const float w = wg[g] * rden;
            o[0] += w * bflo(raw.x); o[1] += w * bfhi(raw.x); o[2] += w * bflo(raw.y); o[3] += w * bfhi(raw.y); o[4] += w * bflo(raw.z); o[5] += w * bfhi(raw.z); o[6] += w * bflo(raw.w); o[7] += w * bfhi(raw.w); }
        const v4u zr = *(const v4u*)(PROJ + (size_t)row * DIN + C_ZB + lane * 8);
        v4u w; w.x = pk2(o[0] * silu(bflo(zr.x)), o[1] * silu(bfhi(zr.x))); w.y = pk2(o[2] * silu(bflo(zr.y)), o[3] * silu(bfhi(zr.y)));
        w.z = pk2(o[4] * silu(bflo(zr.z)), o[5] * silu(bfhi(zr.z))); w.w = pk2(o[6] * silu(bflo(zr.w)), o[7] * silu(bfhi(zr.w)));
        *(v4u*)(YB + (size_t)row * 512 + lane * 8) = w;
    }
    xcd_barrier(xbar);
    {
        if (bx < 128) sg_merge_task(bx, YA, YB, WPA_T, WPB_T, PROJ, MRG, wave, lane);
        pg8::Gemm gm{YA, WPA_T, MP, DM, DM}; pg8::StaticOrder S; S.init(MP, DM, G, bx);
        pg8::EpiGateA E{PROJ, PART};
        pg8::gemm_phase<pg8::EpiGateA, pg8::StaticOrder, true, true>(lds, gm, S, E);
    }
    {
        pg8::Gemm gm{YB, WPB_T, MP, DM, 512}; pg8::StaticOrder S; S.init(MP, DM, G, bx);
        pg8::EpiGateB E{PROJ, PART, MRG};
        pg8::gemm_phase<pg8::EpiGateB, pg8::StaticOrder, true, true>(lds, gm, S, E);
    }
    xcd_barrier(xbar);
    {
        if (bx < 128) sg_out_task(bx, MRG, WOUT_T, OUTB, wave, lane);
        pg8::Gemm gm{MRG, WOUT_T, MP, DM, DM}; pg8::StaticOrder S; S.init(MP, DM, G, bx);
        pg8::EpiF32 E{OUTB};
        pg8::gemm_phase<pg8::EpiF32, pg8::StaticOrder, true, true>(lds, gm, S, E);
    }
    xcd_barrier(xbar);
    for (int rb = gw; rb < MT / 8; rb += NGW) {
        const int rowb = rb * 8;
        const float* gate = MOD + (rowb < MP ? (rowb >> 11) : 8 + ((rowb - MP) >> 3)) * 3072 + 2048;
        f32x4 gt[4];
#pragma unroll
        for (int j = 0; j < 4; ++j) { const int c = 4 * lane + 256 * j; f32x4 a = (f32x4){0.f, 0.f, 0.f, 0.f};
#pragma unroll
            for (int q = 0; q < 4; ++q) a += *(const f32x4*)(gate + (size_t)q * 40 * 3072 + c);
            gt[j] = a * *(const f32x4*)(gpost + c); }
        const float* xb = rowb < MP ? xp + (size_t)rowb * DM : xs + (size_t)(rowb - MP) * DM;
#pragma unroll 1
        for (int i0 = 0; i0 < 8; i0 += 4) {
            v2u ov[4][4]; f32x4 xv[4][4];
#pragma unroll
            for (int i = 0; i < 4; ++i)
#pragma unroll
                for (int j = 0; j < 4; ++j) { ov[i][j] = ((const v2u*)(OUTB + (size_t)(rowb + i0 + i) * DM))[lane + 64 * j]; xv[i][j] = ((const f32x4*)(xb + (size_t)(i0 + i) * DM))[lane + 64 * j]; }
#pragma unroll
            for (int i = 0; i < 4; ++i) { f32x4 v[4]; float ss = 0.f;
#pragma unroll
                for (int j = 0; j < 4; ++j) { v[j] = (f32x4){bflo(ov[i][j].x), bfhi(ov[i][j].x), bflo(ov[i][j].y), bfhi(ov[i][j].y)}; ss += (v[j][0] * v[j][0] + v[j][1] * v[j][1]) + (v[j][2] * v[j][2] + v[j][3] * v[j][3]); }
                const float rstd = rsqrtf(wave_sum(ss) * (1.f / DM) + EPS);
#pragma unroll
                for (int j = 0; j < 4; ++j) { const int c = 4 * lane + 256 * j;
                    *(f32x4*)(out + (size_t)(rowb + i0 + i) * DM + c) = xv[i][j] + gt[j] * (v[j] * rstd); } } }
    }
}

extern "C" void kernel_launch(void* const* d_in, const int* in_sizes, int n_in, void* d_out, int out_size, void* d_ws, size_t ws_size, hipStream_t stream) {
    static int grid = 0;
    if (grid == 0) {
        if (n_in != 19 || (size_t)out_size != O_END || ws_size < WS_END) { fprintf(stderr, "kernel_launch: unexpected shapes: n_in %d out %d ws %zu\n", n_in, out_size, ws_size); grid = -1; return; }
        int dev = 0, cus = 0, per_cu = 0;
        if (hipGetDevice(&dev) != hipSuccess || hipDeviceGetAttribute(&cus, hipDeviceAttributeMultiprocessorCount, dev) != hipSuccess) { fprintf(stderr, "kernel_launch: device query failed\n"); grid = -1; return; }
        if (hipFuncSetAttribute((const void*)fwd_kernel, hipFuncAttributeMaxDynamicSharedMemorySize, LDS_BYTES) != hipSuccess) { fprintf(stderr, "kernel_launch: hipFuncSetAttribute failed\n"); grid = -1; return; }
        if (hipOccupancyMaxActiveBlocksPerMultiprocessor(&per_cu, (const void*)fwd_kernel, NTHR, LDS_BYTES) != hipSuccess || per_cu < 1) { fprintf(stderr, "kernel_launch: occupancy query says %d blocks per CU\n", per_cu); }
        (void)hipGetLastError();
        grid = cus;
    }
    if (grid < 0) return;
    if (hipMemsetAsync((char*)d_ws + 16384, 0, 16384, stream) != hipSuccess) { fprintf(stderr, "kernel_launch: memset of the barrier words failed\n"); return; }
    Args a{};
    for (int i = 0; i < 19; ++i) a.in[i] = (const float*)d_in[i];
    a.out = (float*)d_out; a.ws = (unsigned char*)d_ws;
    void* kargs[] = {&a};
    hipError_t e = hipLaunchCooperativeKernel((const void*)fwd_kernel, dim3(grid), dim3(NTHR), kargs, LDS_BYTES, stream);
    if (e != hipSuccess) fprintf(stderr, "kernel_launch: cooperative launch failed: %s (grid %d)\n", hipGetErrorString(e), grid);
}
```

Measured before the change: 843.1 us.

## Fuse branch projections into one K-concatenated GEMM with mid-loop gate rescale

Branch A and B projections are now one GEMM over concatenated weights (K = 1536). Partway through the K loop, a mid hook rescales the accumulators by sigmoid(gate_a)/sigmoid(gate_b), so a single epilogue applies gate_b and the intermediate PART buffer round trip disappears. Several other changes land at the same time: the gMLP phase gets software prefetch and reuses staged W_s, attention and gMLP work orders are reversed, sample-path merge and output tasks become split-K MFMA tasks spread across more blocks, and sigmoid/silu use a fast reciprocal. The gate ratio trick risks overflow or precision loss, which the -60 clamp only partly guards against.

```diff
diff --git a/kernel.hip b/kernel.hip
--- a/kernel.hip
+++ b/kernel.hip
@@ -88,6 +88,7 @@
         const bool has_next = S.next(ui + 1, nxt);
         const char* nA = has_next ? (const char*)g.A + (size_t)nxt.pm * tstep : cA; const char* nB = has_next ? (const char*)g.Bt + (size_t)nxt.pn * tstep : cB;
         for (int t = 0; t < nt; t += 2) {
+            if constexpr (Epi::HAS_MID) { if (t == Epi::MID_T) E.mid(acc, cur, wr, wc, fr, fq); }
             const bool last = (t == nt - 2);
             const char* a1 = cA + (size_t)(t + 1) * kstep;
             const char* a2 = last ? nA : cA + (size_t)(t + 2) * kstep; const char* b2 = last ? nB : cB + (size_t)(t + 2) * kstep;
@@ -183,8 +184,8 @@
 __device__ __forceinline__ float bflo(unsigned w) { return __builtin_bit_cast(float, w << 16); }
 __device__ __forceinline__ float bfhi(unsigned w) { return __builtin_bit_cast(float, w & 0xffff0000u); }
 __device__ __forceinline__ float bf2f(bf16 h) { return __builtin_bit_cast(float, (unsigned)h << 16); }
-__device__ __forceinline__ float sigm(float x) { return 1.f / (1.f + __expf(-x)); }
-__device__ __forceinline__ float silu(float x) { return x / (1.f + __expf(-x)); }
+__device__ __forceinline__ float sigm(float x) { return __builtin_amdgcn_rcpf(1.f + __expf(-x)); }
+__device__ __forceinline__ float silu(float x) { return x * __builtin_amdgcn_rcpf(1.f + __expf(-x)); }
 __device__ __forceinline__ float wave_sum(float v) {
 #pragma unroll
     for (int o = 1; o < 64; o <<= 1) v += __shfl_xor(v, o);
@@ -267,7 +268,7 @@
 
 namespace pg8 {
 struct EpiProj {
-    static constexpr bool PERM = true, AFTER_DRAIN = false;
+    static constexpr bool PERM = true, AFTER_DRAIN = false, HAS_MID = false; static constexpr int MID_T = -1;
     bf16_t* P; float* out; float* vst;
     __device__ __forceinline__ void operator()(const f32x4 (&acc)[2][2][4][2], const Unit& u, int wr, int wc, int fr, int fq) const {
         const int row0 = u.pm * BM + wr * 64 + fr;
@@ -311,44 +312,49 @@
         }
     }
 };
-struct EpiGateA {
-    static constexpr bool PERM = true, AFTER_DRAIN = false;
-    const bf16_t* P; bf16_t* part;
+struct EpiMerge {
+    static constexpr bool PERM = true, AFTER_DRAIN = false, HAS_MID = true; static constexpr int MID_T = 16;
+    const bf16_t* P; bf16_t* mrg;
+    __device__ __forceinline__ void mid(f32x4 (&acc)[2][2][4][2], const Unit& u, int wr, int wc, int fr, int fq) const {
+        int ln = (int)__builtin_amdgcn_mbcnt_hi(~0u, __builtin_amdgcn_mbcnt_lo(~0u, 0u));
+        asm volatile("" : "+v"(ln));
+        const int row0 = u.pm * BM + wr * 64 + (ln & 15); const int colt = u.pn * BM + wc * 32 + 8 * (ln >> 4);
+#pragma unroll
+        for (int ai = 0; ai < 2; ++ai)
+#pragma unroll
+            for (int m = 0; m < 4; ++m) { const size_t row = (size_t)(row0 + ai * HALF + m * 16); const bf16_t* gp = P + row * DIN + colt;
+#pragma unroll
+                for (int bj = 0; bj < 2; ++bj)
+#pragma unroll
+                    for (int n = 0; n < 2; ++n) { typedef unsigned u32x2 __attribute__((ext_vector_type(2)));
+                        const u32x2 ga = *(const u32x2*)(gp + C_GA + bj * HALF + 4 * n), gb = *(const u32x2*)(gp + C_GB + bj * HALF + 4 * n);
+                        f32x4 r;
+                        r[0] = (1.f + __expf(-fmaxf(bflo(gb.x), -60.f))) * __builtin_amdgcn_rcpf(1.f + __expf(-bflo(ga.x)));
+                        r[1] = (1.f + __expf(-fmaxf(bfhi(gb.x), -60.f))) * __builtin_amdgcn_rcpf(1.f + __expf(-bfhi(ga.x)));
+                        r[2] = (1.f + __expf(-fmaxf(bflo(gb.y), -60.f))) * __builtin_amdgcn_rcpf(1.f + __expf(-bflo(ga.y)));
+                        r[3] = (1.f + __expf(-fmaxf(bfhi(gb.y), -60.f))) * __builtin_amdgcn_rcpf(1.f + __expf(-bfhi(ga.y)));
+                        acc[ai][bj][m][n] *= r;
+                        __builtin_amdgcn_sched_barrier(0); }
+                asm volatile("" ::: "memory"); }
+    }
     __device__ __forceinline__ void operator()(const f32x4 (&acc)[2][2][4][2], const Unit& u, int wr, int wc, int fr, int fq) const {
         const int row0 = u.pm * BM + wr * 64 + fr; const int colt = u.pn * BM + wc * 32 + 8 * fq;
 #pragma unroll
         for (int ai = 0; ai < 2; ++ai)
 #pragma unroll
-            for (int m = 0; m < 4; ++m) { const size_t row = (size_t)(row0 + ai * HALF + m * 16); const bf16_t* gp = P + row * DIN + C_GA + colt; bf16_t* pp = part + row * DM + colt;
+            for (int m = 0; m < 4; ++m) { const size_t row = (size_t)(row0 + ai * HALF + m * 16); const bf16_t* gp = P + row * DIN + C_GB + colt;
 #pragma unroll
                 for (int bj = 0; bj < 2; ++bj) { const u32x4 gw = *(const u32x4*)(gp + bj * HALF); const f32x4 a0 = acc[ai][bj][m][0], a1 = acc[ai][bj][m][1];
-                    f32x4 o0, o1; o0[0] = a0[0] * sigm(bflo(gw.x)); o0[1] = a0[1] * sigm(bfhi(gw.x)); o0[2] = a0[2] * sigm(bflo(gw.y)); o0[3] = a0[3] * sigm(bfhi(gw.y));
-                    o1[0] = a1[0] * sigm(bflo(gw.z)); o1[1] = a1[1] * sigm(bfhi(gw.z)); o1[2] = a1[2] * sigm(bflo(gw.w)); o1[3] = a1[3] * sigm(bfhi(gw.w));
-                    u32x4 w; w.x = cvt_pk_bf16(o0[0], o0[1]); w.y = cvt_pk_bf16(o0[2], o0[3]); w.z = cvt_pk_bf16(o1[0], o1[1]); w.w = cvt_pk_bf16(o1[2], o1[3]);
-                    *(u32x4*)(pp + bj * HALF) = w; } }
-    }
-};
-struct EpiGateB {
-    static constexpr bool PERM = true, AFTER_DRAIN = false;
-    const bf16_t* P; const bf16_t* part; bf16_t* mrg;
-    __device__ __forceinline__ void operator()(const f32x4 (&acc)[2][2][4][2], const Unit& u, int wr, int wc, int fr, int fq) const {
-        const int row0 = u.pm * BM + wr * 64 + fr; const int colt = u.pn * BM + wc * 32 + 8 * fq;
-#pragma unroll
-        for (int ai = 0; ai < 2; ++ai)
-#pragma unroll
-            for (int m = 0; m < 4; ++m) { const size_t row = (size_t)(row0 + ai * HALF + m * 16); const bf16_t* gp = P + row * DIN + C_GB + colt; const bf16_t* pp = part + row * DM + colt;
-#pragma unroll
-                for (int bj = 0; bj < 2; ++bj) { const u32x4 gw = *(const u32x4*)(gp + bj * HALF); const f32x4 a0 = acc[ai][bj][m][0], a1 = acc[ai][bj][m][1];
-                    const u32x4 pw = *(const u32x4*)(pp + bj * HALF);
-                    const f32x4 p0 = (f32x4){bflo(pw.x), bfhi(pw.x), bflo(pw.y), bfhi(pw.y)}, p1 = (f32x4){bflo(pw.z), bfhi(pw.z), bflo(pw.w), bfhi(pw.w)};
-                    f32x4 o0, o1; o0[0] = p0[0] + a0[0] * sigm(bflo(gw.x)); o0[1] = p0[1] + a0[1] * sigm(bfhi(gw.x)); o0[2] = p0[2] + a0[2] * sigm(bflo(gw.y)); o0[3] = p0[3] + a0[3] * sigm(bfhi(gw.y));
-                    o1[0] = p1[0] + a1[0] * sigm(bflo(gw.z)); o1[1] = p1[1] + a1[1] * sigm(bfhi(gw.z)); o1[2] = p1[2] + a1[2] * sigm(bflo(gw.w)); o1[3] = p1[3] + a1[3] * sigm(bfhi(gw.w));
-                    u32x4 w; w.x = cvt_pk_bf16(o0[0], o0[1]); w.y = cvt_pk_bf16(o0[2], o0[3]); w.z = cvt_pk_bf16(o1[0], o1[1]); w.w = cvt_pk_bf16(o1[2], o1[3]);
+                    const float b[8] = {bflo(gw.x), bfhi(gw.x), bflo(gw.y), bfhi(gw.y), bflo(gw.z), bfhi(gw.z), bflo(gw.w), bfhi(gw.w)};
+                    float o[8];
+#pragma unroll
+                    for (int e = 0; e < 8; ++e) o[e] = (e < 4 ? a0[e & 3] : a1[e & 3]) * __builtin_amdgcn_rcpf(1.f + __expf(-fmaxf(b[e], -60.f)));
+                    u32x4 w; w.x = cvt_pk_bf16(o[0], o[1]); w.y = cvt_pk_bf16(o[2], o[3]); w.z = cvt_pk_bf16(o[4], o[5]); w.w = cvt_pk_bf16(o[6], o[7]);
                     *(u32x4*)(mrg + row * DM + colt + bj * HALF) = w; } }
     }
 };
 struct EpiF32 {
-    static constexpr bool PERM = true, AFTER_DRAIN = false;
+    static constexpr bool PERM = true, AFTER_DRAIN = false, HAS_MID = false; static constexpr int MID_T = -1;
     bf16_t* O;
     __device__ __forceinline__ void operator()(const f32x4 (&acc)[2][2][4][2], const Unit& u, int wr, int wc, int fr, int fq) const {
         const int row0 = u.pm * BM + wr * 64 + fr; const int colt = u.pn * BM + wc * 32 + 8 * fq;
@@ -364,7 +370,7 @@
 };
 }
 
-__device__ __forceinline__ void p0_transpose_item(const float* W, int K, int N, bf16* WT, int row_off, LAS float* scr, int item, int lane) {
+__device__ __forceinline__ void p0_transpose_item(const float* W, int K, int N, bf16* WT, int ldk, int koff, LAS float* scr, int item, int lane) {
     const int nblk = N / 32, kb = item / nblk, nb = item % nblk, k0 = 64 * kb, n0 = 32 * nb;
 #pragma unroll
     for (int i = 0; i < 32; ++i) { const int kk = 2 * i + (lane >> 5); scr[kk * 33 + (lane & 31)] = W[(size_t)(k0 + kk) * N + n0 + (lane & 31)]; }
@@ -373,7 +379,7 @@
 #pragma unroll
     for (int j = 0; j < 4; ++j) { const int n = (lane >> 3) + 8 * j; const LAS float* s = scr + (8 * c) * 33 + n;
         v4u o; o.x = pk2(s[0 * 33], s[1 * 33]); o.y = pk2(s[2 * 33], s[3 * 33]); o.z = pk2(s[4 * 33], s[5 * 33]); o.w = pk2(s[6 * 33], s[7 * 33]);
-        *(GAS v4u*)(WT + (size_t)(row_off + n0 + n) * K + k0 + 8 * c) = o; }
+        *(GAS v4u*)(WT + (size_t)(n0 + n) * ldk + koff + k0 + 8 * c) = o; }
     LDS_WAIT(); asm volatile("" ::: "memory");
 }
 __device__ __forceinline__ void mod_task(int task, const float* cp, const float* cs, const float* Wc, const float* bc, float* MODP, LAS unsigned char* lds, int tid, int wave, int lane) {
@@ -402,7 +408,7 @@
 typedef short s16x4 __attribute__((ext_vector_type(4)));
 __device__ __forceinline__ s16x4 lds_tr(const LAS bf16* p) { return __builtin_bit_cast(s16x4, __builtin_amdgcn_ds_read_tr16_b64_v4i16((LAS s16x4*)p)); }
 __device__ __forceinline__ void att_decode(int idx, int& g, int& b, int& h, int& d, int& n, int& r) {
-    g = idx >> 10; int rem = idx & 1023; b = rem >> 7; rem &= 127; h = rem >> 4; const int sub = rem & 15;
+    b = 7 - idx / 384; int rem = idx % 384; g = rem >> 7; rem &= 127; h = rem >> 4; const int sub = rem & 15;
     if (g == 0) { d = 1; n = sub; r = 0; } else if (g == 1) { d = 4; r = sub >> 2; n = sub & 3; } else { d = 16; r = sub; n = 0; }
 }
 __device__ __forceinline__ void att_prefetch(int idx, const bf16* PROJ, int tid, int wave, int lane, v4u (&kk)[4], v4u (&vv)[4], bf16x8& Q0, bf16x8& Q1) {
@@ -469,69 +475,75 @@
     if (fq == 0) { float* mp = ML + (((size_t)g * MT + rowq) * 8 + h) * 2; *(f32x2*)mp = (f32x2){mx, l}; }
 }
 
-__device__ __forceinline__ void gmlp_item(int idx, const bf16* PROJ, const float* VST, const float* Wsp, const float* bsp, const float* lng, const float* lnb, bf16* YA,
-                                          LAS unsigned char* lds, int tid, int wave, int lane) {
-    const int ci = idx >> 3, g = idx & 7; const int row0 = ci * 128;
+#define GM_PREFETCH(idx_) do { const int ci_ = 127 - ((idx_) >> 3), g_ = (idx_) & 7; const int r0_ = ci_ * 128; \
+        st0 = ((const f32x4*)(VST + (size_t)(r0_ + s) * 32))[2 * cp]; st1 = ((const f32x4*)(VST + (size_t)(r0_ + s) * 32))[2 * cp + 1]; \
+        const bf16* vp_ = PROJ + (size_t)(r0_ + s) * DIN + C_V + g_ * 128 + cp * 32; \
+        _Pragma("unroll") for (int c = 0; c < 4; ++c) vraw[c] = *(const v4u*)(vp_ + 8 * c); \
+        const bf16* up_ = PROJ + (size_t)(r0_ + t) * DIN + g_ * 128 + 4 * fq; \
+        _Pragma("unroll") for (int ct = 0; ct < 8; ++ct) { uu[ct] = *(const v2u*)(up_ + C_U + 16 * ct); zz[ct] = *(const v2u*)(up_ + C_Z + 16 * ct); } } while (0)
+__device__ __forceinline__ void gmlp_phase(int bx, int G, int n_items, const bf16* PROJ, const float* VST, const float* Wsp, const float* bsp, const float* lng, const float* lnb, bf16* YA,
+                                           LAS unsigned char* lds, int tid, int wave, int lane) {
     LAS bf16* VN = (LAS bf16*)lds;
     LAS bf16* WS = (LAS bf16*)(lds + 34816);
     const int s = tid >> 2, cp = tid & 3;
     const int fr = lane & 15, fq = lane >> 4;
     const int t = 16 * wave + fr;
-    const f32x4 st0 = ((const f32x4*)(VST + (size_t)(row0 + s) * 32))[2 * cp], st1 = ((const f32x4*)(VST + (size_t)(row0 + s) * 32))[2 * cp + 1];
-    const bf16* vp = PROJ + (size_t)(row0 + s) * DIN + C_V + g * 128 + cp * 32;
-    v4u vraw[4];
-#pragma unroll
-    for (int c = 0; c < 4; ++c) vraw[c] = *(const v4u*)(vp + 8 * c);
-    const float* wp = Wsp + ((size_t)g * 128 + s) * 128 + cp * 32;
-    f32x4 wv[8];
-#pragma unroll
-    for (int c = 0; c < 8; ++c) wv[c] = ((const f32x4*)wp)[c];
-    const size_t rowt = (size_t)row0 + t;
-    const bf16* up = PROJ + rowt * DIN + g * 128 + 4 * fq;
-    v2u uu[8], zz[8];
-#pragma unroll
-    for (int ct = 0; ct < 8; ++ct) { uu[ct] = *(const v2u*)(up + C_U + 16 * ct); zz[ct] = *(const v2u*)(up + C_Z + 16 * ct); }
-    const float bs = bsp[g * 128 + t];
-    float sm = (st0[0] + st0[2]) + (st1[0] + st1[2]), sq = (st0[1] + st0[3]) + (st1[1] + st1[3]);
-    sm += __shfl_xor(sm, 1); sm += __shfl_xor(sm, 2); sq += __shfl_xor(sq, 1); sq += __shfl_xor(sq, 2);
-    const float mu = sm * (1.f / 1024.f); const float rstd = rsqrtf(sq * (1.f / 1024.f) - mu * mu + EPS);
-#pragma unroll
-    for (int c = 0; c < 4; ++c) { const f32x4 a = wv[2 * c], b2 = wv[2 * c + 1]; const int s0 = cp * 32 + 8 * c;
-        float v[8] = {a[0], a[1], a[2], a[3], b2[0], b2[1], b2[2], b2[3]};
-#pragma unroll
-        for (int e = 0; e < 8; ++e) v[e] = (s0 + e <= s) ? v[e] : 0.f;
-        v4u w; w.x = pk2(v[0], v[1]); w.y = pk2(v[2], v[3]); w.z = pk2(v[4], v[5]); w.w = pk2(v[6], v[7]);
-        *(LAS v4u*)(WS + s * 136 + s0) = w; }
-#pragma unroll
-    for (int c = 0; c < 4; ++c) { const v4u raw = vraw[c]; const int ch = g * 128 + cp * 32 + 8 * c;
-        const f32x4 g0 = *(const f32x4*)(lng + ch), g1 = *(const f32x4*)(lng + ch + 4), b0 = *(const f32x4*)(lnb + ch), b1 = *(const f32x4*)(lnb + ch + 4);
-        v4u w;
-        w.x = pk2((bflo(raw.x) - mu) * rstd * g0[0] + b0[0], (bfhi(raw.x) - mu) * rstd * g0[1] + b0[1]);
-        w.y = pk2((bflo(raw.y) - mu) * rstd * g0[2] + b0[2], (bfhi(raw.y) - mu) * rstd * g0[3] + b0[3]);
-        w.z = pk2((bflo(raw.z) - mu) * rstd * g1[0] + b1[0], (bfhi(raw.z) - mu) * rstd * g1[1] + b1[1]);
-        w.w = pk2((bflo(raw.w) - mu) * rstd * g1[2] + b1[2], (bfhi(raw.w) - mu) * rstd * g1[3] + b1[3]);
-        *(LAS v4u*)(VN + s * 136 + cp * 32 + 8 * c) = w; }
-    __syncthreads();
-    const int nks = (wave >> 1) + 1;
-    f32x4 acc[8];
-#pragma unroll
-    for (int ct = 0; ct < 8; ++ct) acc[ct] = (f32x4){0.f, 0.f, 0.f, 0.f};
-#pragma unroll
-    for (int ks = 0; ks < 4; ++ks) {
-        if (ks < nks) { const bf16x8 Wf = *(const LAS bf16x8*)(WS + t * 136 + 32 * ks + 8 * fq);
-            const LAS bf16* vb = VN + (32 * ks + 8 * fq + (fr >> 2)) * 136 + 4 * (fr & 3);
-#pragma unroll
-            for (int ct = 0; ct < 8; ++ct) { const s16x4 va = lds_tr(vb + 16 * ct), vb2 = lds_tr(vb + 4 * 136 + 16 * ct);
-                const bf16x8 Vf = (bf16x8){va[0], va[1], va[2], va[3], vb2[0], vb2[1], vb2[2], vb2[3]};
-                acc[ct] = __builtin_amdgcn_mfma_f32_16x16x32_bf16(Vf, Wf, acc[ct], 0, 0, 0); } }
-    }
-    bf16* yp = YA + rowt * DM + g * 128 + 4 * fq;
-#pragma unroll
-    for (int ct = 0; ct < 8; ++ct) {
-        const float y0 = bflo(uu[ct].x) * (acc[ct][0] + bs) * silu(bflo(zz[ct].x)), y1 = bfhi(uu[ct].x) * (acc[ct][1] + bs) * silu(bfhi(zz[ct].x));
-        const float y2 = bflo(uu[ct].y) * (acc[ct][2] + bs) * silu(bflo(zz[ct].y)), y3 = bfhi(uu[ct].y) * (acc[ct][3] + bs) * silu(bfhi(zz[ct].y));
-        v2u w; w.x = pk2(y0, y1); w.y = pk2(y2, y3); *(v2u*)(yp + 16 * ct) = w; }
-    __syncthreads();
+    int g_staged = -1;
+    f32x4 st0, st1; v4u vraw[4]; v2u uu[8], zz[8];
+    int it = bx;
+    if (it < n_items) GM_PREFETCH(it);
+    for (; it < n_items; it += G) {
+        const int ci = 127 - (it >> 3), g = it & 7; const int row0 = ci * 128;
+        if (g != g_staged) {
+            const float* wp = Wsp + ((size_t)g * 128 + s) * 128 + cp * 32;
+#pragma unroll
+            for (int c = 0; c < 4; ++c) { const f32x4 a = ((const f32x4*)wp)[2 * c], b2 = ((const f32x4*)wp)[2 * c + 1]; const int s0 = cp * 32 + 8 * c;
+                float v[8] = {a[0], a[1], a[2], a[3], b2[0], b2[1], b2[2], b2[3]};
+#pragma unroll
+                for (int e = 0; e < 8; ++e) v[e] = (s0 + e <= s) ? v[e] : 0.f;
+                v4u w; w.x = pk2(v[0], v[1]); w.y = pk2(v[2], v[3]); w.z = pk2(v[4], v[5]); w.w = pk2(v[6], v[7]);
+                *(LAS v4u*)(WS + s * 136 + s0) = w; }
+            g_staged = g;
+        }
+        float sm = (st0[0] + st0[2]) + (st1[0] + st1[2]), sq = (st0[1] + st0[3]) + (st1[1] + st1[3]);
+        sm += __shfl_xor(sm, 1); sm += __shfl_xor(sm, 2); sq += __shfl_xor(sq, 1); sq += __shfl_xor(sq, 2);
+        const float mu = sm * (1.f / 1024.f); const float rstd = rsqrtf(sq * (1.f / 1024.f) - mu * mu + EPS);
+#pragma unroll
+        for (int c = 0; c < 4; ++c) { const v4u raw = vraw[c]; const int ch = g * 128 + cp * 32 + 8 * c;
+            const f32x4 g0 = *(const f32x4*)(lng + ch), g1 = *(const f32x4*)(lng + ch + 4), b0 = *(const f32x4*)(lnb + ch), b1 = *(const f32x4*)(lnb + ch + 4);
+            v4u w;
+            w.x = pk2((bflo(raw.x) - mu) * rstd * g0[0] + b0[0], (bfhi(raw.x) - mu) * rstd * g0[1] + b0[1]);
+            w.y = pk2((bflo(raw.y) - mu) * rstd * g0[2] + b0[2], (bfhi(raw.y) - mu) * rstd * g0[3] + b0[3]);
+            w.z = pk2((bflo(raw.z) - mu) * rstd * g1[0] + b1[0], (bfhi(raw.z) - mu) * rstd * g1[1] + b1[1]);
+            w.w = pk2((bflo(raw.w) - mu) * rstd * g1[2] + b1[2], (bfhi(raw.w) - mu) * rstd * g1[3] + b1[3]);
+            *(LAS v4u*)(VN + s * 136 + cp * 32 + 8 * c) = w; }
+        v2u cu[8], cz[8];
+#pragma unroll
+        for (int ct = 0; ct < 8; ++ct) { cu[ct] = uu[ct]; cz[ct] = zz[ct]; }
+        __syncthreads();
+        if (it + G < n_items) GM_PREFETCH(it + G);
+        const int nks = (wave >> 1) + 1;
+        f32x4 acc[8];
+#pragma unroll
+        for (int ct = 0; ct < 8; ++ct) acc[ct] = (f32x4){0.f, 0.f, 0.f, 0.f};
+#pragma unroll
+        for (int ks = 0; ks < 4; ++ks) {
+            if (ks < nks) { const bf16x8 Wf = *(const LAS bf16x8*)(WS + t * 136 + 32 * ks + 8 * fq);
+                const LAS bf16* vb = VN + (32 * ks + 8 * fq + (fr >> 2)) * 136 + 4 * (fr & 3);
+#pragma unroll
+                for (int ct = 0; ct < 8; ++ct) { const s16x4 va = lds_tr(vb + 16 * ct), vb2 = lds_tr(vb + 4 * 136 + 16 * ct);
+                    const bf16x8 Vf = (bf16x8){va[0], va[1], va[2], va[3], vb2[0], vb2[1], vb2[2], vb2[3]};
+                    acc[ct] = __builtin_amdgcn_mfma_f32_16x16x32_bf16(Vf, Wf, acc[ct], 0, 0, 0); } }
+        }
+        const float bs = bsp[g * 128 + t];
+        bf16* yp = YA + ((size_t)row0 + t) * 1536 + g * 128 + 4 * fq;
+#pragma unroll
+        for (int ct = 0; ct < 8; ++ct) {
+            const float y0 = bflo(cu[ct].x) * (acc[ct][0] + bs) * silu(bflo(cz[ct].x)), y1 = bfhi(cu[ct].x) * (acc[ct][1] + bs) * silu(bfhi(cz[ct].x));
+            const float y2 = bflo(cu[ct].y) * (acc[ct][2] + bs) * silu(bflo(cz[ct].y)), y3 = bfhi(cu[ct].y) * (acc[ct][3] + bs) * silu(bfhi(cz[ct].y));
+            v2u w; w.x = pk2(y0, y1); w.y = pk2(y2, y3); *(v2u*)(yp + 16 * ct) = w; }
+        __syncthreads();
+    }
 }
 
 __device__ __forceinline__ void gmlp_sample_item(int b, const bf16* PROJ, const float* VST, const float* Wsp, const float* bsp, const float* lng, const float* lnb, bf16* YA, float* out,
@@ -555,7 +567,7 @@
 #pragma unroll
         for (int s = 0; s < 8; ++s) if (s <= t) { const float w = Wsp[((size_t)g * 128 + t) * 128 + s]; z0 += w * vn0[s]; z1 += w * vn1[s]; }
         const unsigned uu = *(const unsigned*)(PROJ + (size_t)(r0 + t) * DIN + C_U + ch), zz = *(const unsigned*)(PROJ + (size_t)(r0 + t) * DIN + C_Z + ch);
-        *(unsigned*)(YA + (size_t)(r0 + t) * DM + ch) = pk2(bflo(uu) * z0 * silu(bflo(zz)), bfhi(uu) * z1 * silu(bfhi(zz))); }
+        *(unsigned*)(YA + (size_t)(r0 + t) * 1536 + ch) = pk2(bflo(uu) * z0 * silu(bflo(zz)), bfhi(uu) * z1 * silu(bfhi(zz))); }
     __syncthreads();
 }
 
@@ -615,17 +627,18 @@
 }
 
 template <int MW, int NT>
-__device__ __forceinline__ void sg_mma(f32x4 (&acc)[MW][NT], const bf16* A, const bf16* Bt, int K, int lane) {
+__device__ __forceinline__ void sg_mma(f32x4 (&acc)[MW][NT], const bf16* A, const bf16* Bt, int K, int lane, int lda = 0, int ldb = 0) {
     const int fr = lane & 15, fq = lane >> 4;
-    const bf16* ap = A + (size_t)fr * K + 8 * fq; const bf16* bp = Bt + (size_t)fr * K + 8 * fq;
+    if (lda == 0) lda = K; if (ldb == 0) ldb = K;
+    const bf16* ap = A + (size_t)fr * lda + 8 * fq; const bf16* bp = Bt + (size_t)fr * ldb + 8 * fq;
     constexpr int UNR = (MW * NT == 1) ? 16 : 4;
 #pragma unroll UNR
     for (int ks = 0; ks < K / 32; ++ks) {
         bf16x8 a[MW], b[NT];
 #pragma unroll
-        for (int mi = 0; mi < MW; ++mi) a[mi] = *(const bf16x8*)(ap + (size_t)mi * 16 * K + 32 * ks);
-#pragma unroll
-        for (int ni = 0; ni < NT; ++ni) b[ni] = *(const bf16x8*)(bp + (size_t)ni * 16 * K + 32 * ks);
+        for (int mi = 0; mi < MW; ++mi) a[mi] = *(const bf16x8*)(ap + (size_t)mi * 16 * lda + 32 * ks);
+#pragma unroll
+        for (int ni = 0; ni < NT; ++ni) b[ni] = *(const bf16x8*)(bp + (size_t)ni * 16 * ldb + 32 * ks);
 #pragma unroll
         for (int mi = 0; mi < MW; ++mi)
 #pragma unroll
@@ -654,22 +667,71 @@
             s += __shfl_xor(s, 16); s += __shfl_xor(s, 32); q += __shfl_xor(q, 16); q += __shfl_xor(q, 32);
             if (fq == 0) *(f32x2*)(VST + ((size_t)row * 16 + ((n0 - C_V) >> 6)) * 2) = (f32x2){s, q}; } }
 }
-__device__ __forceinline__ void sg_merge_task(int ts, const bf16* YA, const bf16* YB, const bf16* WPA_T, const bf16* WPB_T, const bf16* PROJ, bf16* MRG, int wave, int lane) {
-    const int fr = lane & 15, fq = lane >> 4; const int n0 = 16 * (ts & 63); const int r0 = MP + 128 * (ts >> 6) + 16 * wave;
-    f32x4 aa[1][1], ab[1][1]; aa[0][0] = (f32x4){0.f, 0.f, 0.f, 0.f}; ab[0][0] = (f32x4){0.f, 0.f, 0.f, 0.f};
-    sg_mma<1, 1>(aa, YA + (size_t)r0 * DM, WPA_T + (size_t)n0 * DM, DM, lane);
-    sg_mma<1, 1>(ab, YB + (size_t)r0 * 512, WPB_T + (size_t)n0 * 512, 512, lane);
-    const size_t row = (size_t)r0 + fr; const int col = n0 + 4 * fq;
-    const v2u ga = *(const v2u*)(PROJ + row * DIN + C_GA + col), gb = *(const v2u*)(PROJ + row * DIN + C_GB + col);
-    const float m0 = aa[0][0][0] * sigm(bflo(ga.x)) + ab[0][0][0] * sigm(bflo(gb.x)), m1 = aa[0][0][1] * sigm(bfhi(ga.x)) + ab[0][0][1] * sigm(bfhi(gb.x));
-    const float m2 = aa[0][0][2] * sigm(bflo(ga.y)) + ab[0][0][2] * sigm(bflo(gb.y)), m3 = aa[0][0][3] * sigm(bfhi(ga.y)) + ab[0][0][3] * sigm(bfhi(gb.y));
-    v2u w; w.x = pk2(m0, m1); w.y = pk2(m2, m3); *(v2u*)(MRG + row * DM + col) = w;
-}
-__device__ __forceinline__ void sg_out_task(int ts, const bf16* MRG, const bf16* WOUT_T, bf16* OUTB, int wave, int lane) {
-    const int fr = lane & 15, fq = lane >> 4; const int n0 = 16 * (ts & 63); const int r0 = MP + 128 * (ts >> 6) + 16 * wave;
-    f32x4 aa[1][1]; aa[0][0] = (f32x4){0.f, 0.f, 0.f, 0.f};
-    sg_mma<1, 1>(aa, MRG + (size_t)r0 * DM, WOUT_T + (size_t)n0 * DM, DM, lane);
-    { v2u w; w.x = pk2(aa[0][0][0], aa[0][0][1]); w.y = pk2(aa[0][0][2], aa[0][0][3]); *(v2u*)(OUTB + ((size_t)r0 + fr) * DM + n0 + 4 * fq) = w; }
+template <int KS>
+__device__ __forceinline__ void sgk_mma(f32x4 (&acc)[2][2], const bf16* A, int lda, const bf16* Bt, int ldb, int lane) {
+    const int fr = lane & 15, fq = lane >> 4;
+    const bf16* ap = A + (size_t)fr * lda + 8 * fq; const bf16* bp = Bt + (size_t)fr * ldb + 8 * fq;
+    bf16x8 a[KS][2], b[KS][2];
+#pragma unroll
+    for (int ks = 0; ks < KS; ++ks)
+#pragma unroll
+        for (int i = 0; i < 2; ++i) { a[ks][i] = *(const bf16x8*)(ap + (size_t)i * 16 * lda + 32 * ks); b[ks][i] = *(const bf16x8*)(bp + (size_t)i * 16 * ldb + 32 * ks); }
+#pragma unroll
+    for (int ks = 0; ks < KS; ++ks)
+#pragma unroll
+        for (int mi = 0; mi < 2; ++mi)
+#pragma unroll
+            for (int ni = 0; ni < 2; ++ni) acc[mi][ni] = __builtin_amdgcn_mfma_f32_16x16x32_bf16(b[ks][ni], a[ks][mi], acc[mi][ni], 0, 0, 0);
+}
+__device__ __forceinline__ void sgk_put(const f32x4 (&acc)[2][2], LAS unsigned char* lds, int prod, int wave, int lane) {
+#pragma unroll
+    for (int mi = 0; mi < 2; ++mi)
+#pragma unroll
+        for (int ni = 0; ni < 2; ++ni) *(LAS f32x4*)(lds + (size_t)(((prod * 8 + wave) * 4 + mi * 2 + ni) * 64 + lane) * 16) = acc[mi][ni];
+}
+__device__ __forceinline__ f32x4 sgk_get(LAS unsigned char* lds, int prod, int tile, int ln) {
+    f32x4 s = (f32x4){0.f, 0.f, 0.f, 0.f};
+#pragma unroll
+    for (int w = 0; w < 8; ++w) s += *(const LAS f32x4*)(lds + (size_t)(((prod * 8 + w) * 4 + tile) * 64 + ln) * 16);
+    return s;
+}
+__device__ __forceinline__ void sg_merge_task(int ts, const bf16* YAB, const bf16* WAB_T, const bf16* PROJ, bf16* MRG, LAS unsigned char* lds, int wave) {
+    int lane = (int)__builtin_amdgcn_mbcnt_hi(~0u, __builtin_amdgcn_mbcnt_lo(~0u, 0u)); asm volatile("" : "+v"(lane));
+    const int tid = wave * 64 + lane;
+    const int r0 = MP + 32 * (ts >> 5), n0 = 32 * (ts & 31);
+    f32x4 aa[2][2], ab[2][2];
+#pragma unroll
+    for (int mi = 0; mi < 2; ++mi)
+#pragma unroll
+        for (int ni = 0; ni < 2; ++ni) { aa[mi][ni] = (f32x4){0.f, 0.f, 0.f, 0.f}; ab[mi][ni] = (f32x4){0.f, 0.f, 0.f, 0.f}; }
+    sgk_mma<4>(aa, YAB + (size_t)r0 * 1536 + 128 * wave, 1536, WAB_T + (size_t)n0 * 1536 + 128 * wave, 1536, lane);
+    sgk_mma<2>(ab, YAB + (size_t)r0 * 1536 + 1024 + 64 * wave, 1536, WAB_T + (size_t)n0 * 1536 + 1024 + 64 * wave, 1536, lane);
+    sgk_put(aa, lds, 0, wave, lane); sgk_put(ab, lds, 1, wave, lane);
+    __syncthreads();
+    if (tid < 256) { const int tile = tid >> 6, ln = tid & 63; const f32x4 sa = sgk_get(lds, 0, tile, ln), sb = sgk_get(lds, 1, tile, ln);
+        const size_t row = (size_t)r0 + 16 * (tile >> 1) + (ln & 15); const int col = n0 + 16 * (tile & 1) + 4 * (ln >> 4);
+        const v2u ga = *(const v2u*)(PROJ + row * DIN + C_GA + col), gb = *(const v2u*)(PROJ + row * DIN + C_GB + col);
+        const float m0 = sa[0] * sigm(bflo(ga.x)) + sb[0] * sigm(bflo(gb.x)), m1 = sa[1] * sigm(bfhi(ga.x)) + sb[1] * sigm(bfhi(gb.x));
+        const float m2 = sa[2] * sigm(bflo(ga.y)) + sb[2] * sigm(bflo(gb.y)), m3 = sa[3] * sigm(bfhi(ga.y)) + sb[3] * sigm(bfhi(gb.y));
+        v2u w; w.x = pk2(m0, m1); w.y = pk2(m2, m3); *(v2u*)(MRG + row * DM + col) = w; }
+    __syncthreads();
+}
+__device__ __forceinline__ void sg_out_task(int ts, const bf16* MRG, const bf16* WOUT_T, bf16* OUTB, LAS unsigned char* lds, int wave) {
+    int lane = (int)__builtin_amdgcn_mbcnt_hi(~0u, __builtin_amdgcn_mbcnt_lo(~0u, 0u)); asm volatile("" : "+v"(lane));
+    const int tid = wave * 64 + lane;
+    const int r0 = MP + 32 * (ts >> 5), n0 = 32 * (ts & 31);
+    f32x4 aa[2][2];
+#pragma unroll
+    for (int mi = 0; mi < 2; ++mi)
+#pragma unroll
+        for (int ni = 0; ni < 2; ++ni) aa[mi][ni] = (f32x4){0.f, 0.f, 0.f, 0.f};
+    sgk_mma<4>(aa, MRG + (size_t)r0 * DM + 128 * wave, DM, WOUT_T + (size_t)n0 * DM + 128 * wave, DM, lane);
+    sgk_put(aa, lds, 0, wave, lane);
+    __syncthreads();
+    if (tid < 256) { const int tile = tid >> 6, ln = tid & 63; const f32x4 sa = sgk_get(lds, 0, tile, ln);
+        const size_t row = (size_t)r0 + 16 * (tile >> 1) + (ln & 15); const int col = n0 + 16 * (tile & 1) + 4 * (ln >> 4);
+        v2u w; w.x = pk2(sa[0], sa[1]); w.y = pk2(sa[2], sa[3]); *(v2u*)(OUTB + row * DM + col) = w; }
+    __syncthreads();
 }
 
 struct Args { const float* in[19]; float* out; unsigned char* ws; };
@@ -686,10 +748,10 @@
     const float* win = args.in[10]; const float* lng = args.in[11]; const float* lnb = args.in[12]; const float* wsp = args.in[13]; const float* bsp = args.in[14];
     const float* wpa = args.in[15]; const float* wpb = args.in[16]; const float* wout = args.in[17]; const float* gpost = args.in[18];
     float* out = args.out; unsigned char* ws = args.ws;
-    bf16* WIN_T = (bf16*)(ws + WS_WIN); bf16* WPA_T = (bf16*)(ws + WS_WPA); bf16* WPB_T = (bf16*)(ws + WS_WPB); bf16* WOUT_T = (bf16*)(ws + WS_WOUT);
+    bf16* WIN_T = (bf16*)(ws + WS_WIN); bf16* WAB_T = (bf16*)(ws + WS_WPA); bf16* WOUT_T = (bf16*)(ws + WS_WOUT);
     float* MOD = (float*)(ws + WS_MOD); float* VST = (float*)(ws + WS_VST); float* ML = (float*)(ws + WS_ML);
-    bf16* H = (bf16*)(ws + WS_H); bf16* YA = (bf16*)(ws + WS_YA); bf16* YB = (bf16*)(ws + WS_YB); bf16* MRG = (bf16*)(ws + WS_MRG); bf16* O3 = (bf16*)(ws + WS_O3);
-    bf16* PART = (bf16*)(ws + WS_PART); bf16* OUTB = (bf16*)(ws + WS_OUT); bf16* PROJ = (bf16*)(ws + WS_PROJ);
+    bf16* H = (bf16*)(ws + WS_H); bf16* YAB = (bf16*)(ws + WS_YA); bf16* MRG = (bf16*)(ws + WS_MRG); bf16* O3 = (bf16*)(ws + WS_O3);
+    bf16* OUTB = (bf16*)(ws + WS_OUT); bf16* PROJ = (bf16*)(ws + WS_PROJ);
 
     unsigned* barw = (unsigned*)(ws + 16384);
     volatile LAS unsigned* bst = (volatile LAS unsigned*)(lds + 139264);
@@ -704,10 +766,10 @@
         constexpr int NITEMS = I_IN + I_PA + I_PB + I_OUT;
         for (int it = gw; it < NITEMS; it += NGW) {
             int r = it;
-            if (r < I_IN) { p0_transpose_item(win, 1024, DIN, WIN_T, 0, scr, r, lane); continue; } r -= I_IN;
-            if (r < I_PA) { p0_transpose_item(wpa, 1024, 1024, WPA_T, 0, scr, r, lane); continue; } r -= I_PA;
-            if (r < I_PB) { p0_transpose_item(wpb, 512, 1024, WPB_T, 0, scr, r, lane); continue; } r -= I_PB;
-            p0_transpose_item(wout, 1024, 1024, WOUT_T, 0, scr, r, lane);
+            if (r < I_IN) { p0_transpose_item(win, 1024, DIN, WIN_T, 1024, 0, scr, r, lane); continue; } r -= I_IN;
+            if (r < I_PA) { p0_transpose_item(wpa, 1024, 1024, WAB_T, 1536, 0, scr, r, lane); continue; } r -= I_PA;
+            if (r < I_PB) { p0_transpose_item(wpb, 512, 1024, WAB_T, 1536, 1024, scr, r, lane); continue; } r -= I_PB;
+            p0_transpose_item(wout, 1024, 1024, WOUT_T, 1024, 0, scr, r, lane);
         }
     }
     xcd_barrier(xbar);
@@ -778,11 +840,11 @@
                 }
             }
         }
-        for (int it = bx; it < N_GM; it += G) gmlp_item(it, PROJ, VST, wsp, bsp, lng, lnb, YA, lds, tid, wave, lane);
+        gmlp_phase(bx, G, N_GM, PROJ, VST, wsp, bsp, lng, lnb, YAB, lds, tid, wave, lane);
         if (!sa_first) {
             for (int it = bx; it < N_SA; it += G) attn_sample_item(it, PROJ, c128, c512, c2048, O3, ML, wave, lane);
         }
-        for (int it = bx; it < N_SG; it += G) gmlp_sample_item(it, PROJ, VST, wsp, bsp, lng, lnb, YA, out, lds, tid, wave, lane);
+        for (int it = bx; it < N_SG; it += G) gmlp_sample_item(it, PROJ, VST, wsp, bsp, lng, lnb, YAB, out, lds, tid, wave, lane);
     }
     xcd_barrier(xbar);
     for (int row = gw; row < MT; row += NGW) {
@@ -802,23 +864,18 @@
         const v4u zr = *(const v4u*)(PROJ + (size_t)row * DIN + C_ZB + lane * 8);
         v4u w; w.x = pk2(o[0] * silu(bflo(zr.x)), o[1] * silu(bfhi(zr.x))); w.y = pk2(o[2] * silu(bflo(zr.y)), o[3] * silu(bfhi(zr.y)));
         w.z = pk2(o[4] * silu(bflo(zr.z)), o[5] * silu(bfhi(zr.z))); w.w = pk2(o[6] * silu(bflo(zr.w)), o[7] * silu(bfhi(zr.w)));
-        *(v4u*)(YB + (size_t)row * 512 + lane * 8) = w;
+        *(v4u*)(YAB + (size_t)row * 1536 + 1024 + lane * 8) = w;
     }
     xcd_barrier(xbar);
     {
-        if (bx < 128) sg_merge_task(bx, YA, YB, WPA_T, WPB_T, PROJ, MRG, wave, lane);
-        pg8::Gemm gm{YA, WPA_T, MP, DM, DM}; pg8::StaticOrder S; S.init(MP, DM, G, bx);
-        pg8::EpiGateA E{PROJ, PART};
-        pg8::gemm_phase<pg8::EpiGateA, pg8::StaticOrder, true, true>(lds, gm, S, E);
-    }
-    {
-        pg8::Gemm gm{YB, WPB_T, MP, DM, 512}; pg8::StaticOrder S; S.init(MP, DM, G, bx);
-        pg8::EpiGateB E{PROJ, PART, MRG};
-        pg8::gemm_phase<pg8::EpiGateB, pg8::StaticOrder, true, true>(lds, gm, S, E);
+        for (int ts = bx; ts < 256; ts += G) sg_merge_task(ts, YAB, WAB_T, PROJ, MRG, lds, wave);
+        pg8::Gemm gm{YAB, WAB_T, MP, DM, 1536}; pg8::StaticOrder S; S.init(MP, DM, G, bx);
+        pg8::EpiMerge E{PROJ, MRG};
+        pg8::gemm_phase<pg8::EpiMerge, pg8::StaticOrder, true, true>(lds, gm, S, E);
     }
     xcd_barrier(xbar);
     {
-        if (bx < 128) sg_out_task(bx, MRG, WOUT_T, OUTB, wave, lane);
+        for (int ts = bx; ts < 256; ts += G) sg_out_task(ts, MRG, WOUT_T, OUTB, lds, wave);
         pg8::Gemm gm{MRG, WOUT_T, MP, DM, DM}; pg8::StaticOrder S; S.init(MP, DM, G, bx);
         pg8::EpiF32 E{OUTB};
         pg8::gemm_phase<pg8::EpiF32, pg8::StaticOrder, true, true>(lds, gm, S, E);
```

Result: faster. 814.1 us (-3.4%).
